# Kernel tuning notes

Measured on AMD Instinct MI355X. Metric: run time of the kernel, lower is better.

## Reference

```python
"""One layer of a chunk-causal hybrid streaming-encoder trunk.

Parallel token mixers (multi-scale causal pooling mixer + multi-head latent
attention) share one combined input projection, are projected to D_MODEL,
merged by per-channel sigmoid gates and passed through one output projection.
This is followed by a gated ConvFFN. Both sub-layers use DeepNorm
post-normalisation. 16 learned meta tokens are prepended and dropped at the end.

Inputs:  x (BATCH, SEQ, D_MODEL) float32 plus parameters (per-layer params carry a
         leading DEPTH axis).
Output:  (BATCH, SEQ, D_MODEL)
"""
import jax, jax.numpy as jnp
from jax import lax
import numpy as np

D_MODEL = 1024
BATCH = 8
SEQ = 4096
DEPTH = 1

CHUNK = 64
N_META = 16
POOL_WINDOWS = (2, 4, 8, 16)
POOL_GROUPS = len(POOL_WINDOWS)
D_POOL = D_MODEL // 2
POOL_GW = D_POOL // POOL_GROUPS
N_HEADS = 8
QK_NOPE = 64
QK_ROPE = 32
V_DIM = 64
Q_LORA = 384
KV_LORA = 256
ROPE_THETA = 10000.0
Q_BLOCK = 128
ATTN_SCALE = (QK_NOPE + QK_ROPE) ** -0.5
N_BRANCH = 2
D_FF = 2816
CONV_W = 3
EPS = 1e-6
ALPHA = (2.0 * DEPTH) ** 0.25
BETA = (8.0 * DEPTH) ** -0.25
SPLIT_SIZES = (D_POOL, Q_LORA, KV_LORA, QK_ROPE, N_BRANCH * D_MODEL)
D_IN = sum(SPLIT_SIZES)
SPLIT_POINTS = tuple(int(v) for v in np.cumsum(SPLIT_SIZES)[:-1])


def layer_norm(x, g, b):
    xf = x.astype(jnp.float32)
    mu = jnp.mean(xf, axis=-1, keepdims=True)
    var = jnp.mean(jnp.square(xf - mu), axis=-1, keepdims=True)
    return ((xf - mu) * lax.rsqrt(var + EPS)).astype(x.dtype) * g + b


def rms_norm(x, g):
    xf = x.astype(jnp.float32)
    ms = jnp.mean(jnp.square(xf), axis=-1, keepdims=True)
    return (xf * lax.rsqrt(ms + EPS)).astype(x.dtype) * g


def rope_tables(L, dtype):
    pos = jnp.arange(L, dtype=jnp.float32)
    inv = ROPE_THETA ** (-jnp.arange(0, QK_ROPE, 2, dtype=jnp.float32) / QK_ROPE)
    ang = pos[:, None] * inv[None, :]
    return jnp.cos(ang).astype(dtype), jnp.sin(ang).astype(dtype)


def apply_rope(x, cos, sin):
    x1, x2 = jnp.split(x, 2, axis=-1)
    return jnp.concatenate([x1 * cos - x2 * sin, x2 * cos + x1 * sin], axis=-1)


def multiscale_pool(v, pool_w, pool_scale):
    """Trailing-window means (windows 2/4/8/16 per channel group) minus the token,
    per-group linear map and per-channel scale. v: (B, L, D_POOL)."""
    B, L, _ = v.shape
    vg = v.reshape(B, L, POOL_GROUPS, POOL_GW)
    cs = jnp.cumsum(vg.astype(jnp.float32), axis=1)
    cs0 = jnp.concatenate([jnp.zeros_like(cs[:, :1]), cs], axis=1)
    t = jnp.arange(L)
    means = []
    for g, w in enumerate(POOL_WINDOWS):
        upper = cs0[:, 1:, g]
        lower = cs0[:, jnp.maximum(t + 1 - w, 0), g]
        cnt = jnp.minimum(t + 1, w).astype(jnp.float32)[None, :, None]
        means.append((upper - lower) / cnt)
    mean = jnp.stack(means, axis=2).astype(v.dtype)
    y = jnp.einsum('blgc,gcd->blgd', mean - vg, pool_w)
    return y.reshape(B, L, D_POOL) * pool_scale


def key_extent(q_last, L):
    """Static number of visible keys for a query block ending at position q_last."""
    c = (q_last - N_META) // CHUNK
    return min(L, N_META + CHUNK * (c + 1))


def mla_attention(c_q, c_kv, k_rope, q_norm_g, w_uq, kv_norm_g, w_uk, w_uv, cos, sin):
    """Multi-head latent attention with block-causal chunk mask.
    c_q: (B,L,Q_LORA), c_kv: (B,L,KV_LORA), k_rope: (B,L,QK_ROPE). Returns (B,L,H*V)."""
    B, L, _ = c_q.shape
    q = jnp.einsum('blr,rhd->blhd', rms_norm(c_q, q_norm_g), w_uq)
    q_nope, q_rope = q[..., :QK_NOPE], q[..., QK_NOPE:]
    q_rope = apply_rope(q_rope, cos[None, :, None, :], sin[None, :, None, :])
    ckv = rms_norm(c_kv, kv_norm_g)
    k_nope = jnp.einsum('blr,rhd->blhd', ckv, w_uk)
    v = jnp.einsum('blr,rhd->blhd', ckv, w_uv)
    k_rope = apply_rope(k_rope, cos[None], sin[None])
    cid = (jnp.arange(L) - N_META) // CHUNK
    neg = jnp.finfo(jnp.float32).min
    outs = []
    for s in range(0, L, Q_BLOCK):
        e = min(s + Q_BLOCK, L)
        ke = key_extent(e - 1, L)
        sc = (jnp.einsum('bqhd,bkhd->bhqk', q_nope[:, s:e], k_nope[:, :ke])
              + jnp.einsum('bqhr,bkr->bhqk', q_rope[:, s:e], k_rope[:, :ke]))
        sc = sc.astype(jnp.float32) * ATTN_SCALE
        mask = cid[s:e, None] >= cid[None, :ke]
        sc = jnp.where(mask[None, None], sc, neg)
        p = jax.nn.softmax(sc, axis=-1).astype(v.dtype)
        outs.append(jnp.einsum('bhqk,bkhd->bqhd', p, v[:, :ke]))
    o = jnp.concatenate(outs, axis=1)
    return o.reshape(B, L, N_HEADS * V_DIM)


def token_mixer(u, w_in, pool_w, pool_scale, p_pool, q_norm_g, w_uq, kv_norm_g, w_uk,
                w_uv, p_mla, b_gate, w_out, cos, sin):
    B, L, _ = u.shape
    z = u @ w_in
    v_pool, c_q, c_kv, k_rope, g_logit = jnp.split(z, SPLIT_POINTS, axis=-1)
    y_pool = multiscale_pool(v_pool, pool_w, pool_scale) @ p_pool
    y_mla = mla_attention(c_q, c_kv, k_rope, q_norm_g, w_uq, kv_norm_g, w_uk, w_uv,
                          cos, sin) @ p_mla
    g = jax.nn.sigmoid(g_logit + b_gate).reshape(B, L, N_BRANCH, D_MODEL)
    merged = g[:, :, 0] * y_pool + g[:, :, 1] * y_mla
    return merged @ w_out


def conv_ffn(h, w_up, conv_w, conv_b, w_down):
    """Gated MLP with causal depthwise conv (width 3) between up-projection and SiLU gate."""
    L = h.shape[1]
    a = h @ w_up
    ap = jnp.pad(a, ((0, 0), (CONV_W - 1, 0), (0, 0)))
    c = ap[:, 0:L] * conv_w[0]
    for k in range(1, CONV_W):
        c = c + ap[:, k:k + L] * conv_w[k]
    c = c + conv_b
    gate, up = jnp.split(c, 2, axis=-1)
    return (jax.nn.silu(gate) * up) @ w_down


def setup_inputs(seed: int = 0) -> dict:
    key = jax.random.key(seed)
    ks = jax.random.split(key, 32)
    f = jnp.float32
    n = lambda k, shape, s: jax.random.normal(k, shape, f) * s
    D = D_MODEL
    return {
        "x": n(ks[0], (BATCH, SEQ, D), 1.0),
        "meta": n(ks[1], (N_META, D), 1.0),
        "ln_in_g": 1.0 + n(ks[2], (D,), 0.02),
        "ln_in_b": n(ks[3], (D,), 0.02),
        "w_in": n(ks[4], (DEPTH, D, D_IN), D ** -0.5),
        "pool_w": n(ks[5], (DEPTH, POOL_GROUPS, POOL_GW, POOL_GW), POOL_GW ** -0.5),
        "pool_scale": 1.0 + n(ks[6], (DEPTH, D_POOL), 0.1),
        "p_pool": n(ks[7], (DEPTH, D_POOL, D), BETA * D_POOL ** -0.5),
        "q_norm_g": 1.0 + n(ks[8], (DEPTH, Q_LORA), 0.02),
        "w_uq": n(ks[9], (DEPTH, Q_LORA, N_HEADS, QK_NOPE + QK_ROPE), Q_LORA ** -0.5),
        "kv_norm_g": 1.0 + n(ks[10], (DEPTH, KV_LORA), 0.02),
        "w_uk": n(ks[11], (DEPTH, KV_LORA, N_HEADS, QK_NOPE), KV_LORA ** -0.5),
        "w_uv": n(ks[12], (DEPTH, KV_LORA, N_HEADS, V_DIM), KV_LORA ** -0.5),
        "p_mla": n(ks[13], (DEPTH, N_HEADS * V_DIM, D), BETA * (N_HEADS * V_DIM) ** -0.5),
        "b_gate": n(ks[14], (DEPTH, N_BRANCH * D), 0.01),
        "w_out": n(ks[15], (DEPTH, D, D), BETA * D ** -0.5),
        "ln1_g": 1.0 + n(ks[16], (DEPTH, D), 0.02),
        "ln1_b": n(ks[17], (DEPTH, D), 0.02),
        "w_ffn_up": n(ks[18], (DEPTH, D, 2 * D_FF), D ** -0.5),
        "ffn_conv_w": n(ks[19], (DEPTH, CONV_W, 2 * D_FF), CONV_W ** -0.5),
        "ffn_conv_b": n(ks[20], (DEPTH, 2 * D_FF), 0.02),
        "w_ffn_down": n(ks[21], (DEPTH, D_FF, D), BETA * D_FF ** -0.5),
        "ln2_g": 1.0 + n(ks[22], (DEPTH, D), 0.02),
        "ln2_b": n(ks[23], (DEPTH, D), 0.02),
    }


def reference(x, meta, ln_in_g, ln_in_b, w_in, pool_w, pool_scale, p_pool, q_norm_g,
              w_uq, kv_norm_g, w_uk, w_uv, p_mla, b_gate, w_out, ln1_g, ln1_b,
              w_ffn_up, ffn_conv_w, ffn_conv_b, w_ffn_down, ln2_g, ln2_b):
    B = x.shape[0]
    h = jnp.concatenate(
        [jnp.broadcast_to(meta[None].astype(x.dtype), (B, N_META, D_MODEL)), x], axis=1)
    L = h.shape[1]
    h = layer_norm(h, ln_in_g, ln_in_b)
    cos, sin = rope_tables(L, h.dtype)
    for i in range(DEPTH):
        t = token_mixer(h, w_in[i], pool_w[i], pool_scale[i], p_pool[i], q_norm_g[i],
                        w_uq[i], kv_norm_g[i], w_uk[i], w_uv[i], p_mla[i], b_gate[i],
                        w_out[i], cos, sin)
        h = layer_norm(ALPHA * h + t, ln1_g[i], ln1_b[i])
        f = conv_ffn(h, w_ffn_up[i], ffn_conv_w[i], ffn_conv_b[i], w_ffn_down[i])
        h = layer_norm(ALPHA * h + f, ln2_g[i], ln2_b[i])
    return h[:, N_META:]
```

## Files before the change

### kernel.hip

```cpp
#include <hip/hip_runtime.h>
#include <hip/hip_cooperative_groups.h>
#include <hip/hip_bf16.h>
#include <cstdio>
#include <cstdint>
#include <cmath>
namespace cg = cooperative_groups;
namespace pg8 {
#define PG8_LAS __attribute__((address_space(3)))
typedef unsigned short bf16_t;
typedef short bf16x8 __attribute__((ext_vector_type(8)));
typedef float f32x4 __attribute__((ext_vector_type(4)));
typedef unsigned u32x4 __attribute__((ext_vector_type(4)));
constexpr int BM = 256, BK = 64, HALF = 128, HTB = HALF * BK * 2  , STAGE_BYTES = 8 * HTB, NXCD = 8, WGM = 8;

__host__ __device__ __forceinline__ int lds_byte(int r, int c) { const int st = (r >> 4) * 2 + (c >> 5), rr = r & 15, cc = c & 31, ob = rr * 64 + cc * 2; return st * 1024 + (ob ^ (((ob >> 9) & 1) << 5)); }
__host__ __device__ __forceinline__ void stage_rc(int b, int& R, int& C) { const int st = b / 1024, sb = b % 1024, swz = sb ^ (((sb >> 9) & 1) << 5); R = (st >> 1) * 16 + swz / 64; C = (st & 1) * 32 + (swz % 64) / 2; }
__host__ __device__ __forceinline__ int perm32(int rho) { const int n = rho >> 4, i = rho & 15; return 8 * (i >> 2) + 4 * n + (i & 3); }

struct Unit { int pm, pn; };
struct Gemm { const bf16_t* A; const bf16_t* Bt; int M, N, K; };

struct StaticOrder {
    int nM, nN, nwg, G, c;
    __host__ __device__ void init(int M, int N, int G_, int c_) { nM = M / BM; nN = N / BM; nwg = nM * nN; G = G_; c = c_; }
    __host__ __device__ bool next(int i, Unit& u) const {
        const long L = (long)i * G + c; if (L >= nwg) return false;
        int wgid = (int)L; { const int q = nwg / NXCD, r = nwg % NXCD, xcd = wgid % NXCD, off = wgid / NXCD; wgid = (xcd < r ? xcd * (q + 1) : r * (q + 1) + (xcd - r) * q) + off; }
        const int nig = WGM * nN, gid = wgid / nig, fm = gid * WGM, gsz = (nM - fm) < WGM ? (nM - fm) : WGM;
        u.pm = fm + ((wgid % nig) % gsz); u.pn = (wgid % nig) / gsz; return true;
    }
    __device__ __forceinline__ void a_ready(const Unit&) const {}
    __device__ __forceinline__ void done(const Unit&) const {}
};

__device__ __forceinline__ unsigned cvt_pk_bf16(float lo, float hi) { unsigned r; asm volatile("v_cvt_pk_bf16_f32 %0, %1, %2" : "=v"(r) : "v"(lo), "v"(hi)); return r; }
typedef float f32x2 __attribute__((ext_vector_type(2)));
__device__ __forceinline__ float bflo(unsigned w) { return __uint_as_float(w << 16); }
__device__ __forceinline__ float bfhi(unsigned w) { return __uint_as_float(w & 0xffff0000u); }
__device__ __forceinline__ float sigm(float x) { return __builtin_amdgcn_rcpf(1.0f + __builtin_amdgcn_exp2f(-1.4426950408889634f * x)); }
__device__ __forceinline__ u32x4 pack8(f32x4 a, f32x4 b) { u32x4 w; w.x = cvt_pk_bf16(a[0], a[1]); w.y = cvt_pk_bf16(a[2], a[3]); w.z = cvt_pk_bf16(b[0], b[1]); w.w = cvt_pk_bf16(b[2], b[3]); return w; }
typedef unsigned u32x2 __attribute__((ext_vector_type(2)));
__device__ __forceinline__ u32x2 pack4(f32x4 a) { u32x2 w; w.x = cvt_pk_bf16(a[0], a[1]); w.y = cvt_pk_bf16(a[2], a[3]); return w; }

struct EpiIn {
    static constexpr bool PERM = true, AFTER_DRAIN = false;
    bf16_t* VP; bf16_t* GATE; bf16_t* LAT; const float* bgate;
    __device__ __forceinline__ void operator()(const f32x4 (&acc)[2][2][4][2], const Unit& u, int wr, int wc, int fr, int fq) const {
        const int row0 = u.pm * BM + wr * 64 + fr;
        bf16_t* base; int ldc, colt; const float* bias = nullptr;
        if (u.pn < 2) { base = VP; ldc = 512; colt = u.pn * 256; }
        else if (u.pn < 10) { base = GATE; ldc = 2048; colt = (u.pn - 2) * 256; bias = bgate; }
        else { base = LAT; ldc = 768; colt = (u.pn - 10) * 256; }
        const int col0 = colt + wc * 32 + 8 * fq;
        f32x4 bv[2][2];
#pragma unroll
        for (int bj = 0; bj < 2; ++bj)
#pragma unroll
            for (int n = 0; n < 2; ++n) bv[bj][n] = bias ? *(const f32x4*)(bias + col0 + bj * HALF + 4 * n) : (f32x4){0.f, 0.f, 0.f, 0.f};
#pragma unroll
        for (int ai = 0; ai < 2; ++ai)
#pragma unroll
            for (int m = 0; m < 4; ++m) { bf16_t* rowp = base + (size_t)(row0 + ai * HALF + m * 16) * ldc + col0;
#pragma unroll
                for (int bj = 0; bj < 2; ++bj) { f32x4 v0 = acc[ai][bj][m][0] + bv[bj][0], v1 = acc[ai][bj][m][1] + bv[bj][1];
                    if (bias) {
#pragma unroll
                        for (int j = 0; j < 4; ++j) { v0[j] = sigm(v0[j]); v1[j] = sigm(v1[j]); } }
                    *(u32x4*)(rowp + bj * HALF) = pack8(v0, v1); } }
    }
};

struct EpiKV {
    static constexpr bool PERM = true, AFTER_DRAIN = false;
    bf16_t* KB; bf16_t* VB; int mode;
    __device__ __forceinline__ void operator()(const f32x4 (&acc)[2][2][4][2], const Unit& u, int wr, int wc, int fr, int fq) const {
        const int row0 = u.pm * BM + wr * 64 + fr;
#pragma unroll
        for (int ai = 0; ai < 2; ++ai)
#pragma unroll
            for (int m = 0; m < 4; ++m) { const size_t row = (size_t)(row0 + ai * HALF + m * 16);
#pragma unroll
                for (int bj = 0; bj < 2; ++bj) { const int c = u.pn * BM + bj * HALF + wc * 32 + 8 * fq;
                    bf16_t* p = mode ? KB + row * 768 + c : ((u.pn < 2) ? KB + row * 768 + (c >> 6) * 96 + (c & 63) : VB + row * 512 + (c - 512));
                    *(u32x4*)p = pack8(acc[ai][bj][m][0], acc[ai][bj][m][1]); } }
    }
};

struct EpiMerge {
    static constexpr bool PERM = true, AFTER_DRAIN = false;
    const bf16_t* GATE; bf16_t* T; int pass;
    __device__ __forceinline__ void operator()(const f32x4 (&acc)[2][2][4][2], const Unit& u, int wr, int wc, int fr, int fq) const {
        const int row0 = u.pm * BM + wr * 64 + fr;
#pragma unroll
        for (int ai = 0; ai < 2; ++ai)
#pragma unroll
            for (int m = 0; m < 4; ++m) { const size_t row = (size_t)(row0 + ai * HALF + m * 16);
#pragma unroll
                for (int bj = 0; bj < 2; ++bj) { const int c = u.pn * BM + bj * HALF + wc * 32 + 8 * fq;
                    const u32x4 g = *(const u32x4*)(GATE + row * 2048 + pass * 1024 + c);
                    f32x4 v0 = acc[ai][bj][m][0], v1 = acc[ai][bj][m][1];
                    v0 = v0 * (f32x4){bflo(g.x), bfhi(g.x), bflo(g.y), bfhi(g.y)}; v1 = v1 * (f32x4){bflo(g.z), bfhi(g.z), bflo(g.w), bfhi(g.w)};
                    bf16_t* p = T + row * 1024 + c;
                    if (pass) { const u32x4 t = *(const u32x4*)p; v0 = v0 + (f32x4){bflo(t.x), bfhi(t.x), bflo(t.y), bfhi(t.y)}; v1 = v1 + (f32x4){bflo(t.z), bfhi(t.z), bflo(t.w), bfhi(t.w)}; }
                    *(u32x4*)p = pack8(v0, v1); } }
    }
};

struct EpiOut {
    static constexpr bool PERM = true, AFTER_DRAIN = false;
    const float* x; const float* meta; const float* stats; const float* g; const float* b; float* out; float* xmeta; float alpha;
    __device__ __forceinline__ void operator()(const f32x4 (&acc)[2][2][4][2], const Unit& u, int wr, int wc, int fr, int fq) const {
        const int row0 = u.pm * BM + wr * 64 + fr;
#pragma unroll
        for (int bj = 0; bj < 2; ++bj) { const int c = u.pn * BM + bj * HALF + wc * 32 + 8 * fq;
            const f32x4 g0 = *(const f32x4*)(g + c), g1 = *(const f32x4*)(g + c + 4), b0 = *(const f32x4*)(b + c), b1 = *(const f32x4*)(b + c + 4);
#pragma unroll
            for (int ai = 0; ai < 2; ++ai)
#pragma unroll
                for (int m = 0; m < 4; ++m) { const int row = row0 + ai * HALF + m * 16;
                    const float* src; float* dst;
                    if (row < 32768) { src = x + (size_t)row * 1024 + c; dst = out + (size_t)row * 1024 + c; }
                    else { const int rr = row - 32768; src = rr < 16 ? meta + (size_t)rr * 1024 + c : nullptr; dst = xmeta + (size_t)rr * 1024 + c; }
                    f32x4 h0 = (f32x4){0.f, 0.f, 0.f, 0.f}, h1 = h0;
                    if (src) { const float mean = stats[2 * row], rstd = stats[2 * row + 1];
                        h0 = (*(const f32x4*)src - mean) * rstd * g0 + b0; h1 = (*(const f32x4*)(src + 4) - mean) * rstd * g1 + b1; }
                    *(f32x4*)dst = h0 * alpha + acc[ai][bj][m][0]; *(f32x4*)(dst + 4) = h1 * alpha + acc[ai][bj][m][1]; }
        }
    }
};

__device__ __forceinline__ float dpp_shr1(float cur, float prev) {
    const int t = __builtin_amdgcn_update_dpp(0, __float_as_int(prev), 0x121, 0xf, 0xf, false);
    return __int_as_float(__builtin_amdgcn_update_dpp(t, __float_as_int(cur), 0x111, 0xf, 0xf, false));
}
__device__ __forceinline__ float dpp_shr2(float cur, float prev) {
    const int t = __builtin_amdgcn_update_dpp(0, __float_as_int(prev), 0x122, 0xf, 0xf, false);
    return __int_as_float(__builtin_amdgcn_update_dpp(t, __float_as_int(cur), 0x112, 0xf, 0xf, false));
}
struct EpiUp {
    static constexpr bool PERM = false, AFTER_DRAIN = false;
    const float* cw; const float* cb; bf16_t* ACT; bf16_t* HALO;
    __device__ __forceinline__ void operator()(const f32x4 (&acc)[2][2][4][2], const Unit& u, int wr, int wc, int fr, int fq) const {
#pragma unroll
        for (int n = 0; n < 2; ++n) {
            const int jcol = u.pn * 128 + wc * 32 + 16 * n + 4 * fq;
            const int dcol = u.pn * 256 + wc * 32 + 16 * n + 4 * fq;
            const f32x4 wg0 = *(const f32x4*)(cw + jcol), wg1 = *(const f32x4*)(cw + 5632 + jcol), wg2 = *(const f32x4*)(cw + 2 * 5632 + jcol), bg = *(const f32x4*)(cb + jcol);
            const f32x4 wu0 = *(const f32x4*)(cw + 2816 + jcol), wu1 = *(const f32x4*)(cw + 5632 + 2816 + jcol), wu2 = *(const f32x4*)(cw + 2 * 5632 + 2816 + jcol), bu = *(const f32x4*)(cb + 2816 + jcol);
#pragma unroll
            for (int ai = 0; ai < 2; ++ai) {
                f32x4 pg = (f32x4){0.f, 0.f, 0.f, 0.f}, pu = pg;
#pragma unroll
                for (int m = 0; m < 4; ++m) {
                    const f32x4 ag = acc[ai][0][m][n], au = acc[ai][1][m][n];
                    f32x4 g1, g2, u1, u2;
#pragma unroll
                    for (int j = 0; j < 4; ++j) { g1[j] = dpp_shr1(ag[j], pg[j]); g2[j] = dpp_shr2(ag[j], pg[j]); u1[j] = dpp_shr1(au[j], pu[j]); u2[j] = dpp_shr2(au[j], pu[j]); }
                    const f32x4 cgv = wg2 * ag + wg1 * g1 + wg0 * g2 + bg, cuv = wu2 * au + wu1 * u1 + wu0 * u2 + bu;
                    f32x4 a;
#pragma unroll
                    for (int j = 0; j < 4; ++j) a[j] = cgv[j] * sigm(cgv[j]) * cuv[j];
                    const int row = u.pm * BM + ai * HALF + wr * 64 + m * 16 + fr;
                    if (!(m == 0 && fr < 2)) *(u32x2*)(ACT + (size_t)row * 2816 + jcol) = pack4(a);
                    if ((m == 0 && fr < 2) || (m == 3 && fr >= 14)) {
                        const int slot = (m == 0) ? fr : fr - 12, g64 = u.pm * 4 + ai * 2 + wr;
                        bf16_t* hp = HALO + ((size_t)g64 * 4 + slot) * 5632 + dcol;
                        *(u32x2*)hp = pack4(ag); *(u32x2*)(hp + 128) = pack4(au);
                    }
                    pg = ag; pu = au;
                }
            }
        }
    }
};

struct EpiDown {
    static constexpr bool PERM = true, AFTER_DRAIN = false;
    float* out; const float* stats; const float* g; const float* b; float alpha;
    __device__ __forceinline__ void operator()(const f32x4 (&acc)[2][2][4][2], const Unit& u, int wr, int wc, int fr, int fq) const {
        const int row0 = u.pm * BM + wr * 64 + fr;
#pragma unroll
        for (int bj = 0; bj < 2; ++bj) { const int c = u.pn * BM + bj * HALF + wc * 32 + 8 * fq;
            const f32x4 g0 = *(const f32x4*)(g + c), g1 = *(const f32x4*)(g + c + 4), b0 = *(const f32x4*)(b + c), b1 = *(const f32x4*)(b + c + 4);
#pragma unroll
            for (int ai = 0; ai < 2; ++ai)
#pragma unroll
                for (int m = 0; m < 4; ++m) { const int row = row0 + ai * HALF + m * 16;
                    float* p = out + (size_t)row * 1024 + c; const float mean = stats[2 * row], rstd = stats[2 * row + 1];
                    const f32x4 h0 = (*(const f32x4*)p - mean) * rstd * g0 + b0, h1 = (*(const f32x4*)(p + 4) - mean) * rstd * g1 + b1;
                    *(f32x4*)p = h0 * alpha + acc[ai][bj][m][0]; *(f32x4*)(p + 4) = h1 * alpha + acc[ai][bj][m][1]; }
        }
    }
};
template <class Epi, class Sched, bool ALIGN_EPI = false, bool SP2 = false>
__device__ __forceinline__ void gemm_phase(PG8_LAS unsigned char* lds, const Gemm g, const Sched& S, const Epi& E) {
    const int tid = threadIdx.x, wid = __builtin_amdgcn_readfirstlane(tid >> 6), lane = tid & 63, wr = wid >> 2, wc = wid & 3, fr = lane & 15, fq = lane >> 4;
    const int K = g.K, nt = K / BK;
    unsigned voffA[2], voffB[2];
#pragma unroll
    for (int i = 0; i < 2; ++i) { int R, C; stage_rc(tid * 16 + i * 8192, R, C); const int Rb = Epi::PERM ? ((R & ~31) + perm32(R & 31)) : R;
        voffA[i] = (unsigned)(R * K + C) * 2u; voffB[i] = (unsigned)(Rb * K + C) * 2u; }
    const size_t kstep = (size_t)(BK * 2);
    const size_t hstep = (size_t)HALF * K * 2;
    const size_t tstep = 2 * hstep;
    const unsigned ldsw = (unsigned)wid * 1024u;
    const int aoff = lds_byte(wr * 64 + fr, fq * 8), boff = lds_byte(wc * 32 + fr, fq * 8);
#define PG8_SA(b, h) (((b) * 2 + (h)) * HTB)
#define PG8_SB(b, h) ((4 + (b) * 2 + (h)) * HTB)
#define PG8_STAGE(bufoff, gbase, voff) do { _Pragma("unroll") for (int _i = 0; _i < 2; ++_i) \
        __builtin_amdgcn_global_load_lds((const unsigned*)((const char*)(gbase) + (voff)[_i]), (PG8_LAS unsigned*)(lds + (bufoff) + ldsw + _i * 8192), 16, 0, 0); } while (0)
#define PG8_LDA(dst, b, h) do { _Pragma("unroll") for (int m = 0; m < 4; ++m) _Pragma("unroll") for (int k = 0; k < 2; ++k) dst[m][k] = *(const PG8_LAS bf16x8*)(lds + PG8_SA(b, h) + aoff + m * 2048 + k * 1024); } while (0)
#define PG8_LDB(dst, b, h) do { _Pragma("unroll") for (int n = 0; n < 2; ++n) _Pragma("unroll") for (int k = 0; k < 2; ++k) dst[n][k] = *(const PG8_LAS bf16x8*)(lds + PG8_SB(b, h) + boff + n * 2048 + k * 1024); } while (0)
#define PG8_MMA(ai, bj, At, Bt) do { __builtin_amdgcn_s_setprio(1); _Pragma("unroll") for (int m = 0; m < 4; ++m) _Pragma("unroll") for (int n = 0; n < 2; ++n) _Pragma("unroll") for (int k = 0; k < 2; ++k) \
        acc[ai][bj][m][n] = __builtin_amdgcn_mfma_f32_16x16x32_bf16(Bt[n][k], At[m][k], acc[ai][bj][m][n], 0, 0, 0); __builtin_amdgcn_s_setprio(0); } while (0)
#define PG8_WAIT_V(n) asm volatile("s_waitcnt vmcnt(" #n ")" ::: "memory")
#define PG8_WAIT_L(n) asm volatile("s_waitcnt lgkmcnt(" #n ")" ::: "memory")
#define PG8_BAR __builtin_amdgcn_s_barrier()
#define PG8_SCHED __builtin_amdgcn_sched_barrier(0)
    Unit cur, nxt; int ui = 0;
    if (!S.next(0, cur)) return;
    f32x4 acc[2][2][4][2];
#pragma unroll
    for (int a = 0; a < 2; ++a)
#pragma unroll
        for (int b = 0; b < 2; ++b)
#pragma unroll
            for (int m = 0; m < 4; ++m)
#pragma unroll
                for (int n = 0; n < 2; ++n) acc[a][b][m][n] = (f32x4){0.f, 0.f, 0.f, 0.f};
    bf16x8 At[4][2], B0[2][2], B1[2][2];
    const char* cA = (const char*)g.A + (size_t)cur.pm * tstep; const char* cB = (const char*)g.Bt + (size_t)cur.pn * tstep;
    S.a_ready(cur);
    if constexpr (SP2) {
        PG8_STAGE(PG8_SB(0, 0), cB, voffB); PG8_STAGE(PG8_SB(0, 1), cB + hstep, voffB); PG8_STAGE(PG8_SA(0, 0), cA, voffA); PG8_STAGE(PG8_SA(0, 1), cA + hstep, voffA);
        if (wr == 1) PG8_BAR;
        PG8_WAIT_V(2); PG8_BAR;
        PG8_STAGE(PG8_SB(1, 0), cB + kstep, voffB); PG8_STAGE(PG8_SA(1, 0), cA + kstep, voffA); PG8_STAGE(PG8_SB(1, 1), cB + hstep + kstep, voffB);
        PG8_WAIT_V(6); PG8_BAR;
    } else {
        PG8_STAGE(PG8_SB(0, 0), cB, voffB); PG8_STAGE(PG8_SA(0, 0), cA, voffA); PG8_STAGE(PG8_SB(0, 1), cB + hstep, voffB); PG8_STAGE(PG8_SA(0, 1), cA + hstep, voffA);
        if (wr == 1) PG8_BAR;
        PG8_WAIT_V(4); PG8_BAR;
        PG8_STAGE(PG8_SB(1, 0), cB + kstep, voffB); PG8_STAGE(PG8_SA(1, 0), cA + kstep, voffA); PG8_STAGE(PG8_SB(1, 1), cB + hstep + kstep, voffB);
        PG8_WAIT_V(6); PG8_BAR;
    }
    for (;;) {
        const bool has_next = S.next(ui + 1, nxt);
        const char* nA = has_next ? (const char*)g.A + (size_t)nxt.pm * tstep : cA; const char* nB = has_next ? (const char*)g.Bt + (size_t)nxt.pn * tstep : cB;
        for (int t = 0; t < nt; t += 2) {
            const bool last = (t == nt - 2);
            const char* a1 = cA + (size_t)(t + 1) * kstep;
            const char* a2 = last ? nA : cA + (size_t)(t + 2) * kstep; const char* b2 = last ? nB : cB + (size_t)(t + 2) * kstep;
            const char* a3 = a2 + kstep; const char* b3 = b2 + kstep;
            if (last && has_next) S.a_ready(nxt);
            if constexpr (SP2) {
            PG8_LDB(B0, 0, 0); PG8_LDB(B1, 0, 1); PG8_SCHED; PG8_LDA(At, 0, 0); PG8_STAGE(PG8_SA(1, 1), a1 + hstep, voffA);
            PG8_WAIT_V(8); PG8_WAIT_L(0); PG8_BAR; PG8_MMA(0, 0, At, B0); PG8_MMA(0, 1, At, B1); PG8_BAR; PG8_SCHED;
            PG8_LDA(At, 0, 1); PG8_STAGE(PG8_SB(0, 0), b2, voffB); PG8_STAGE(PG8_SB(0, 1), b2 + hstep, voffB); PG8_STAGE(PG8_SA(0, 0), a2, voffA);
            PG8_WAIT_V(8); PG8_WAIT_L(0); PG8_BAR; PG8_MMA(1, 0, At, B0); PG8_MMA(1, 1, At, B1); PG8_BAR; PG8_SCHED;
            PG8_LDB(B0, 1, 0); PG8_LDB(B1, 1, 1); PG8_SCHED; PG8_LDA(At, 1, 0); PG8_STAGE(PG8_SA(0, 1), a2 + hstep, voffA);
            PG8_WAIT_V(8); PG8_WAIT_L(0); PG8_BAR; PG8_MMA(0, 0, At, B0); PG8_MMA(0, 1, At, B1); PG8_BAR; PG8_SCHED;
            PG8_LDA(At, 1, 1); PG8_STAGE(PG8_SB(1, 0), b3, voffB); PG8_STAGE(PG8_SB(1, 1), b3 + hstep, voffB); PG8_STAGE(PG8_SA(1, 0), a3, voffA);
            PG8_WAIT_V(8); PG8_WAIT_L(0); PG8_BAR; PG8_MMA(1, 0, At, B0); PG8_MMA(1, 1, At, B1); PG8_BAR; PG8_SCHED;
            } else {
            PG8_LDB(B0, 0, 0); PG8_SCHED; PG8_LDA(At, 0, 0); PG8_STAGE(PG8_SA(1, 1), a1 + hstep, voffA);
            PG8_WAIT_L(8); PG8_BAR; PG8_WAIT_L(0); PG8_MMA(0, 0, At, B0); PG8_BAR; PG8_SCHED;
            PG8_LDB(B1, 0, 1); PG8_STAGE(PG8_SB(0, 0), b2, voffB);
            PG8_BAR; PG8_WAIT_L(0); PG8_MMA(0, 1, At, B1); PG8_BAR;
            PG8_LDA(At, 0, 1); PG8_STAGE(PG8_SA(0, 0), a2, voffA);
            PG8_BAR; PG8_WAIT_L(0); PG8_MMA(1, 0, At, B0); PG8_BAR; PG8_SCHED;
            PG8_STAGE(PG8_SB(0, 1), b2 + hstep, voffB);
            PG8_WAIT_V(6); PG8_BAR; PG8_MMA(1, 1, At, B1); PG8_BAR;
            PG8_LDB(B0, 1, 0); PG8_SCHED; PG8_LDA(At, 1, 0); PG8_STAGE(PG8_SA(0, 1), a2 + hstep, voffA);
            PG8_WAIT_L(8); PG8_BAR; PG8_WAIT_L(0); PG8_MMA(0, 0, At, B0); PG8_BAR; PG8_SCHED;
            PG8_LDB(B1, 1, 1); PG8_STAGE(PG8_SB(1, 0), b3, voffB);
            PG8_BAR; PG8_WAIT_L(0); PG8_MMA(0, 1, At, B1); PG8_BAR;
            PG8_LDA(At, 1, 1); PG8_STAGE(PG8_SA(1, 0), a3, voffA);
            PG8_BAR; PG8_WAIT_L(0); PG8_MMA(1, 0, At, B0); PG8_BAR; PG8_SCHED;
            PG8_STAGE(PG8_SB(1, 1), b3 + hstep, voffB);
            PG8_WAIT_V(6); PG8_BAR; PG8_MMA(1, 1, At, B1); PG8_BAR;
            }
        }
        if constexpr (ALIGN_EPI) { if (wr == 0) PG8_BAR; }
        if constexpr (!Epi::AFTER_DRAIN) { E(acc, cur, wr, wc, fr, fq); S.done(cur); }
        if (!has_next) break;
#pragma unroll
        for (int a = 0; a < 2; ++a)
#pragma unroll
            for (int b = 0; b < 2; ++b)
#pragma unroll
                for (int m = 0; m < 4; ++m)
#pragma unroll
                    for (int n = 0; n < 2; ++n) acc[a][b][m][n] = (f32x4){0.f, 0.f, 0.f, 0.f};
        cur = nxt; cA = nA; cB = nB; ++ui;
        if constexpr (ALIGN_EPI) { if (wr == 1) PG8_BAR; }
    }
    PG8_WAIT_V(0);
    if constexpr (!ALIGN_EPI) { if (wr == 0) PG8_BAR; }
    PG8_BAR;
    if constexpr (Epi::AFTER_DRAIN) { E.fused(acc, cur, wr, wc, fr, fq, lds, wid, lane); S.done(cur); }
#undef PG8_SA
#undef PG8_SB
#undef PG8_STAGE
#undef PG8_LDA
#undef PG8_LDB
#undef PG8_MMA
#undef PG8_WAIT_V
#undef PG8_WAIT_L
#undef PG8_BAR
#undef PG8_SCHED
}
}
namespace att {
using bf16=__hip_bfloat16;
using bf16x8=__attribute__((ext_vector_type(8)))short;
using s16x4=__attribute__((ext_vector_type(4)))short;
using f32x16=__attribute__((ext_vector_type(16)))float;
using u32x4=__attribute__((ext_vector_type(4)))unsigned;
__device__ __forceinline__ int crow(int r,int hi){return (r&3)+8*(r>>2)+4*hi;}
#define SBAR() __builtin_amdgcn_sched_barrier(0)
__device__ __forceinline__ void glds16(const void*gsrc,unsigned lds_dst){unsigned keep;
  asm volatile("s_mov_b32 %0, m0\n\ts_mov_b32 m0, %2\n\ts_nop 0\n\tglobal_load_lds_dwordx4 %1, off\n\ts_mov_b32 m0, %0":"=&s"(keep):"v"(gsrc),"s"(lds_dst):"memory");}
__device__ __forceinline__ float max3f(float a,float b,float c){float r;asm("v_max3_f32 %0, %1, %2, %3":"=v"(r):"v"(a),"v"(b),"v"(c));return r;}
__device__ __forceinline__ float max2f(float a,float b){float r;asm("v_max_f32_e32 %0, %1, %2":"=v"(r):"v"(a),"v"(b));return r;}
__device__ __forceinline__ float fadd_s(float a,float b){float r;asm("v_add_f32_e32 %0, %1, %2":"=v"(r):"v"(a),"v"(b));return r;}
__device__ __forceinline__ float fsub_s(float a,float b){float r;asm("v_sub_f32_e32 %0, %1, %2":"=v"(r):"v"(a),"v"(b));return r;}
typedef float f32x2_t __attribute__((ext_vector_type(2))); typedef __bf16 bf16x2_t __attribute__((ext_vector_type(2)));
__device__ __forceinline__ unsigned cvtpk_s(float lo,float hi){f32x2_t v={lo,hi};bf16x2_t b=__builtin_convertvector(v,bf16x2_t);return __builtin_bit_cast(unsigned,b);}
typedef __attribute__((address_space(3))) const char* lds_cptr;
typedef short v4i16_t __attribute__((ext_vector_type(4)));
__device__ __forceinline__ float rowmax(const f32x16&p0,const f32x16&p1){
  float a=max3f(p0[0],p0[1],p1[0]),b=max3f(p0[2],p0[3],p1[1]);a=max3f(a,p1[2],p1[3]);
  #pragma unroll
  for(int r=4;r<16;r+=4){a=max3f(a,p0[r],p0[r+1]);b=max3f(b,p0[r+2],p0[r+3]);a=max3f(a,p1[r],p1[r+1]);b=max3f(b,p1[r+2],p1[r+3]);}
  const float m=max2f(a,b);
  auto rr=__builtin_amdgcn_permlane32_swap(__float_as_uint(m),__float_as_uint(m),false,false);
  return max2f(__uint_as_float(rr[0]),__uint_as_float(rr[1]));
}
__device__ __forceinline__ void pv(f32x16*o,int vb,bf16x8 pa0,bf16x8 pa1,bf16x8 pa2,bf16x8 pa3){
  #pragma unroll
  for(int d0=0;d0<2;++d0){s16x4 lo[4],hi[4];
    #pragma unroll
    for(int ks=0;ks<4;++ks){
      asm volatile("ds_read_b64_tr_b16 %0,%1 offset:%c2":"=&v"(lo[ks]):"v"(vb),"i"(d0*4096+ks*1024):"memory");
      asm volatile("ds_read_b64_tr_b16 %0,%1 offset:%c2":"=&v"(hi[ks]):"v"(vb),"i"(d0*4096+ks*1024+512):"memory");}
    asm volatile("s_waitcnt lgkmcnt(0)":::"memory");SBAR();
    #define PK(k) (bf16x8){lo[k][0],lo[k][1],lo[k][2],lo[k][3],hi[k][0],hi[k][1],hi[k][2],hi[k][3]}
    o[d0]=__builtin_amdgcn_mfma_f32_32x32x16_bf16(pa0,PK(0),o[d0],0,0,0);
    o[d0]=__builtin_amdgcn_mfma_f32_32x32x16_bf16(pa1,PK(1),o[d0],0,0,0);
    o[d0]=__builtin_amdgcn_mfma_f32_32x32x16_bf16(pa2,PK(2),o[d0],0,0,0);
    o[d0]=__builtin_amdgcn_mfma_f32_32x32x16_bf16(pa3,PK(3),o[d0],0,0,0);
    #undef PK
  }
}
constexpr int KSLOT = 12288, VSLOT = 8192;
constexpr int L_K = 0, L_V = 2 * KSLOT, L_WS = L_V + 2 * VSLOT, L_OST = L_WS + 8 * 64 * 4, L_BYTES = L_OST + 8 * 4096;
typedef __attribute__((address_space(3))) float* lds_fptr;
__device__ __forceinline__ void attn_unit(long qrow0, long kvrow0, int h, int NT, int qb4, const bf16* Q, const bf16* __restrict__ K, const bf16* __restrict__ V, bf16* O, const float* rope, char* shm) {
  const int tid = threadIdx.x, lane = tid & 63, r32 = lane & 31, hi = lane >> 5; const int wid = __builtin_amdgcn_readfirstlane(tid >> 6);
  const bf16* Qw = Q + (qrow0 + wid * 32) * 768 + h * 96;
  const unsigned lds0 = (unsigned)(uintptr_t)shm;
  const lds_cptr shm3 = (lds_cptr)shm;
  const lds_fptr wsf = (lds_fptr)(shm3 + L_WS) + wid * 64;
  const bf16* Kh = K + h * 96; const bf16* Vh = V + h * 64;
  const long koff = (long)lane * 768 + wid * 8;
  const long voff = (long)(16 * (wid & 3) + (lane >> 2)) * 512 + (wid >> 2) * 32 + (lane & 3) * 8;
#define ATT_DMA(t, slot) do { const long trow_ = ((t) == 0) ? 32768l : kvrow0 + (long)((t) - 1) * 64; \
    const bf16* kt_ = Kh + trow_ * 768 + koff; \
    glds16(kt_, (unsigned)__builtin_amdgcn_readfirstlane(lds0 + L_K + (slot) * KSLOT + wid * 1024)); \
    if (wid < 4) glds16(kt_ + 64, (unsigned)__builtin_amdgcn_readfirstlane(lds0 + L_K + (slot) * KSLOT + (8 + wid) * 1024)); \
    glds16(Vh + trow_ * 512 + voff, (unsigned)__builtin_amdgcn_readfirstlane(lds0 + L_V + (slot) * VSLOT + wid * 1024)); } while (0)
  ATT_DMA(0, 0);
  bf16x8 qr[6];
#pragma unroll
  for (int d0 = 0; d0 < 6; ++d0) qr[d0] = *reinterpret_cast<const bf16x8*>(&Qw[(long)r32 * 768 + d0 * 16 + hi * 8]);
  {
    const long qrow = qrow0 + wid * 32 + r32; const int pos = (qb4 < 0) ? (int)(qrow - 32768) : (int)(qrow & 4095) + 16;
    const float* rp = rope + ((size_t)pos * 16 + 8 * hi) * 2;
    bf16x8 a = qr[4], b = qr[5];
#pragma unroll
    for (int jj = 0; jj < 4; ++jj) { const __attribute__((ext_vector_type(4))) float cs = *(const __attribute__((ext_vector_type(4))) float*)(rp + 4 * jj);
#pragma unroll
      for (int e = 0; e < 2; ++e) { const int j = 2 * jj + e; const float c = cs[2 * e], sn = cs[2 * e + 1];
        const float x1 = __uint_as_float((unsigned)(unsigned short)a[j] << 16), x2 = __uint_as_float((unsigned)(unsigned short)b[j] << 16);
        const unsigned w = cvtpk_s(x1 * c - x2 * sn, x2 * c + x1 * sn);
        a[j] = (short)(w & 0xffffu); b[j] = (short)(w >> 16); } }
    qr[4] = a; qr[5] = b; }
  const int nvis = (qb4 < 0) ? 1 : 2 + qb4 + (wid >> 1);
  const int vb0 = (int)(lds0 + L_V) + ((lane >> 4) & 1) * 32 + (lane & 3) * 8 + (4 * hi + ((lane & 15) >> 2)) * 64;
  float m_run = -1e30f, l_run = 0.f; f32x16 o[2]; o[0] = f32x16{}; o[1] = f32x16{};
  for (int t = 0; t < NT; ++t) {
    asm volatile("s_waitcnt vmcnt(0) lgkmcnt(0)\n\ts_barrier" ::: "memory");
    if (t + 1 < NT) ATT_DMA(t + 1, (t + 1) & 1);
    if (t < nvis) {
      const int slot = t & 1;
      const lds_cptr kp = shm3 + L_K + slot * KSLOT + hi * 1024 + r32 * 16;
      f32x16 p0 = f32x16{}, p1 = f32x16{};
#pragma unroll
      for (int d0 = 0; d0 < 6; ++d0) {
        const bf16x8 b0 = *(const __attribute__((address_space(3))) bf16x8*)(kp + d0 * 2048);
        const bf16x8 b1 = *(const __attribute__((address_space(3))) bf16x8*)(kp + d0 * 2048 + 512);
        p0 = __builtin_amdgcn_mfma_f32_32x32x16_bf16(b0, qr[d0], p0, 0, 0, 0);
        p1 = __builtin_amdgcn_mfma_f32_32x32x16_bf16(b1, qr[d0], p1, 0, 0, 0);
      }
      if (t == 0) {
#pragma unroll
        for (int r = 0; r < 16; ++r) { if (r >= 8) p0[r] = -1e30f; p1[r] = -1e30f; }
      }
      const float rm = rowmax(p0, p1);
      const float m_new = fmaxf(m_run, rm);
      const float f = __builtin_amdgcn_exp2f(m_run - m_new);
      m_run = m_new;
      float sacc = 0.f;
#pragma unroll
      for (int r = 0; r < 16; ++r) { p0[r] = __builtin_amdgcn_exp2f(p0[r] - m_new); p1[r] = __builtin_amdgcn_exp2f(p1[r] - m_new); sacc += p0[r] + p1[r]; }
      l_run = l_run * f + sacc;
      if (hi == 0) wsf[r32] = f;
      asm volatile("s_waitcnt lgkmcnt(0)" ::: "memory");
#pragma unroll
      for (int r = 0; r < 16; ++r) { const float fr_ = wsf[crow(r, hi)]; o[0][r] *= fr_; o[1][r] *= fr_; }
      u32x4 pw0, pw1, pw2, pw3;
#define PKW(P, B) cvtpk_s(P[B], P[(B) + 1])
      pw0 = (u32x4){PKW(p0, 0), PKW(p0, 2), PKW(p0, 4), PKW(p0, 6)}; pw1 = (u32x4){PKW(p0, 8), PKW(p0, 10), PKW(p0, 12), PKW(p0, 14)};
      pw2 = (u32x4){PKW(p1, 0), PKW(p1, 2), PKW(p1, 4), PKW(p1, 6)}; pw3 = (u32x4){PKW(p1, 8), PKW(p1, 10), PKW(p1, 12), PKW(p1, 14)};
#undef PKW
      SBAR();
      pv(o, vb0 + slot * VSLOT, __builtin_bit_cast(bf16x8, pw0), __builtin_bit_cast(bf16x8, pw1), __builtin_bit_cast(bf16x8, pw2), __builtin_bit_cast(bf16x8, pw3));
    }
  }
#undef ATT_DMA
  { auto rr = __builtin_amdgcn_permlane32_swap(__float_as_uint(l_run), __float_as_uint(l_run), false, false); l_run = __uint_as_float(rr[0]) + __uint_as_float(rr[1]); }
  if (hi == 0) wsf[32 + r32] = l_run;
  asm volatile("s_waitcnt lgkmcnt(0)" ::: "memory");
  float rli[16];
#pragma unroll
  for (int r = 0; r < 16; ++r) rli[r] = __builtin_amdgcn_rcpf(wsf[32 + crow(r, hi)]);
  bf16* Ow = O + (qrow0 + wid * 32) * 512 + h * 64;
  { bf16* stg = (bf16*)(shm + L_OST) + wid * 2048;
#pragma unroll
    for (int r = 0; r < 16; ++r) { const int orow = crow(r, hi);
#pragma unroll
      for (int d0 = 0; d0 < 2; ++d0) stg[orow * 64 + d0 * 32 + r32] = __float2bfloat16(o[d0][r] * rli[r]); }
    asm volatile("s_waitcnt lgkmcnt(0)" ::: "memory");
#pragma unroll
    for (int i = 0; i < 4; ++i) { const int row = i * 8 + (lane >> 3), ch = lane & 7; const u32x4 v = *(const u32x4*)(stg + row * 64 + ch * 8); *(u32x4*)(Ow + (long)row * 512 + ch * 8) = v; } }
  asm volatile("s_waitcnt lgkmcnt(0)\n\ts_barrier" ::: "memory");
}
#undef SBAR
}
constexpr int NWAVES = 8;
constexpr int MR = 32768;
constexpr int MP = 33024;
constexpr int DMODEL = 1024, DPOOL = 512, QLORA = 384, KVLORA = 256, DFF = 2816;
constexpr float LN_EPS = 1e-6f;
constexpr float ALPHA = 1.189207115002721f;
constexpr float QSCALE = 0.10206207261596575f * 1.4426950408889634f;
constexpr size_t MiB = 1u << 20;
constexpr size_t WS_STATS0 = 0, WS_STATS1 = 512 * 1024, WS_ROPE = 1 * MiB, WS_XMETA = 2 * MiB, WS_AMETA = 3 * MiB;
constexpr size_t WS_WIN = 4 * MiB, WS_WPP = WS_WIN + 13 * MiB / 2, WS_WUQ = WS_WPP + MiB, WS_WUKV = WS_WUQ + MiB, WS_PMLA = WS_WUKV + MiB / 2, WS_WOUT = WS_PMLA + MiB, WS_WUP = WS_WOUT + 2 * MiB, WS_WDOWN = WS_WUP + 11 * MiB;
static_assert(WS_WDOWN + 6 * MiB <= 36 * MiB, "weights");
constexpr size_t WS_A = 36 * MiB, WS_G = 101 * MiB, WS_VP = 231 * MiB, WS_LAT = 264 * MiB, WS_DP = 313 * MiB, WS_CQN = 346 * MiB, WS_CKVN = 371 * MiB, WS_KB = 388 * MiB, WS_VB = 437 * MiB, WS_HALO = 470 * MiB, WS_END = 493 * MiB;
constexpr size_t WS_ACT = WS_G;

#define GAS __attribute__((address_space(1)))
#define LAS __attribute__((address_space(3)))
typedef unsigned short bf16;
typedef unsigned v4u __attribute__((ext_vector_type(4)));
typedef unsigned v2u __attribute__((ext_vector_type(2)));
typedef float f32x4 __attribute__((ext_vector_type(4)));
typedef float f32x2 __attribute__((ext_vector_type(2)));
#define LDS_WAIT() asm volatile("s_waitcnt lgkmcnt(0)" ::: "memory")
__device__ __forceinline__ unsigned f2bf(float f) { unsigned u = __builtin_bit_cast(unsigned, f); return (u + 0x7fffu + ((u >> 16) & 1u)) >> 16; }
__device__ __forceinline__ unsigned pk2(float lo, float hi) { return f2bf(lo) | (f2bf(hi) << 16); }
__device__ __forceinline__ float blo(unsigned w) { return __uint_as_float(w << 16); }
__device__ __forceinline__ float bhi(unsigned w) { return __uint_as_float(w & 0xffff0000u); }
__device__ __forceinline__ float wave_sum(float v) {
#pragma unroll
    for (int o = 1; o < 64; o <<= 1) v += __shfl_xor(v, o);
    return v;
}

struct Args { const float* in[24]; float* out; unsigned char* ws; int ph_lo, ph_hi; };

__device__ __forceinline__ int remap_col(int mode, int n0) {
    if (mode == 1) return n0 < 512 ? n0 : (n0 < 1184 ? n0 + 2048 : n0 - 672);
    if (mode == 2) { const int j = n0 < 2816 ? n0 : n0 - 2816; return (j >> 7) * 256 + (j & 127) + (n0 < 2816 ? 0 : 128); }
    return n0;
}
__device__ __forceinline__ void p0_transpose_item(const float* W, int K, int N, bf16* WT, int row_off, int mode, LAS float* scr, int item, int lane) {
    const int nblk = N / 32, kb = item / nblk, nb = item % nblk, k0 = 64 * kb, n0 = 32 * nb;
#pragma unroll 8
    for (int i = 0; i < 32; ++i) { const int kk = 2 * i + (lane >> 5); scr[kk * 33 + (lane & 31)] = W[(size_t)(k0 + kk) * N + n0 + (lane & 31)]; }
    LDS_WAIT(); asm volatile("" ::: "memory");
    const int c = lane & 7; const int d0 = row_off + remap_col(mode, n0);
#pragma unroll
    for (int j = 0; j < 4; ++j) { const int n = (lane >> 3) + 8 * j; const LAS float* s = scr + (8 * c) * 33 + n;
        v4u o; o.x = pk2(s[0 * 33], s[1 * 33]); o.y = pk2(s[2 * 33], s[3 * 33]); o.z = pk2(s[4 * 33], s[5 * 33]); o.w = pk2(s[6 * 33], s[7 * 33]);
        *(GAS v4u*)(WT + (size_t)(d0 + n) * K + k0 + 8 * c) = o; }
    LDS_WAIT(); asm volatile("" ::: "memory");
}

__device__ __forceinline__ void ln_row(const float* src, const float* g, const float* b, bf16* obf, float* of32, float* st, int lane) {
    const f32x4* xr = (const f32x4*)src + lane;
    f32x4 v[4]; float s = 0.f;
#pragma unroll
    for (int j = 0; j < 4; ++j) { v[j] = xr[64 * j]; s += (v[j].x + v[j].y) + (v[j].z + v[j].w); }
    const float mean = wave_sum(s) * (1.f / 1024.f); float s2 = 0.f;
#pragma unroll
    for (int j = 0; j < 4; ++j) { v[j] = v[j] - mean; s2 += (v[j].x * v[j].x + v[j].y * v[j].y) + (v[j].z * v[j].z + v[j].w * v[j].w); }
    const float rstd = 1.f / sqrtf(wave_sum(s2) * (1.f / 1024.f) + LN_EPS);
    if (st && lane == 0) { st[0] = mean; st[1] = rstd; }
#pragma unroll
    for (int j = 0; j < 4; ++j) { const f32x4 gg = ((const f32x4*)g)[lane + 64 * j], bb = ((const f32x4*)b)[lane + 64 * j]; const f32x4 y = v[j] * rstd * gg + bb;
        if (obf) ((unsigned long long*)obf)[lane + 64 * j] = (unsigned long long)pk2(y.x, y.y) | ((unsigned long long)pk2(y.z, y.w) << 32);
        if (of32) ((f32x4*)of32)[lane + 64 * j] = y; }
}

__global__ void __launch_bounds__(NWAVES * 64, 2) mk_fwd(Args args) {
    extern __shared__ __attribute__((aligned(16))) unsigned char lds[];
    cg::grid_group grid = cg::this_grid();
    const int tid = threadIdx.x, lane = tid & 63, wave = __builtin_amdgcn_readfirstlane(tid >> 6);
    const int G = gridDim.x, bx = blockIdx.x;
    const int vcu = (G % 8 == 0) ? (bx % 8) * (G / 8) + bx / 8 : bx;
    const int gw = vcu * NWAVES + wave, NGW = G * NWAVES;
    unsigned char* ws = args.ws;
    const float* x = args.in[0]; const float* meta = args.in[1];
    float* stats0 = (float*)(ws + WS_STATS0); float* stats1 = (float*)(ws + WS_STATS1); float* rope = (float*)(ws + WS_ROPE);
    float* xmeta = (float*)(ws + WS_XMETA); float* ameta = (float*)(ws + WS_AMETA);
    bf16* WIN = (bf16*)(ws + WS_WIN); bf16* WPP = (bf16*)(ws + WS_WPP); bf16* WUQ = (bf16*)(ws + WS_WUQ); bf16* WUKV = (bf16*)(ws + WS_WUKV);
    bf16* PMLA = (bf16*)(ws + WS_PMLA); bf16* WOUT = (bf16*)(ws + WS_WOUT); bf16* WUP = (bf16*)(ws + WS_WUP); bf16* WDOWN = (bf16*)(ws + WS_WDOWN);
    bf16* BA = (bf16*)(ws + WS_A); bf16* GATE = (bf16*)(ws + WS_G); bf16* VP = (bf16*)(ws + WS_VP); bf16* LAT = (bf16*)(ws + WS_LAT);
    bf16* DP = (bf16*)(ws + WS_DP); bf16* CQN = (bf16*)(ws + WS_CQN); bf16* CKVN = (bf16*)(ws + WS_CKVN); bf16* KB = (bf16*)(ws + WS_KB); bf16* VB = (bf16*)(ws + WS_VB);
    bf16* HALO = (bf16*)(ws + WS_HALO); bf16* ACT = (bf16*)(ws + WS_ACT);
    bf16* QB = LAT; bf16* OB = VP;
    const int lo = args.ph_lo, hi = args.ph_hi;
#ifndef PHMASK
#define PHMASK 0xfff
#endif
#define IN(k) (((PHMASK >> (k)) & 1) && lo <= (k) && (k) < hi)
#define SEAM(k) do { if (IN(k) && IN((k) + 1)) grid.sync(); } while (0)
    LAS unsigned char* ldsl = (LAS unsigned char*)lds;

    if (IN(0)) {
        LAS float* scr = (LAS float*)(ldsl + wave * 16384);
        constexpr int I_IN = 16 * 101, I_UQ = 6 * 24, I_UK = 4 * 16, I_PM = 8 * 32, I_OUT = 16 * 32, I_UP = 16 * 176, I_DN = 44 * 32;
        constexpr int NITEMS = I_IN + I_UQ + 2 * I_UK + I_PM + I_OUT + I_UP + I_DN;
        for (int it = gw; it < NITEMS; it += NGW) {
            int r = it;
            if (r < I_UP) { p0_transpose_item(args.in[18], 1024, 5632, WUP, 0, 2, scr, r, lane); continue; } r -= I_UP;
            if (r < I_IN) { p0_transpose_item(args.in[4], 1024, 3232, WIN, 0, 1, scr, r, lane); continue; } r -= I_IN;
            if (r < I_DN) { p0_transpose_item(args.in[21], 2816, 1024, WDOWN, 0, 0, scr, r, lane); continue; } r -= I_DN;
            if (r < I_OUT) { p0_transpose_item(args.in[15], 1024, 1024, WOUT, 0, 0, scr, r, lane); continue; } r -= I_OUT;
            if (r < I_PM) { p0_transpose_item(args.in[13], 512, 1024, PMLA, 0, 0, scr, r, lane); continue; } r -= I_PM;
            if (r < I_UQ) { p0_transpose_item(args.in[9], 384, 768, WUQ, 0, 0, scr, r, lane); continue; } r -= I_UQ;
            if (r < I_UK) { p0_transpose_item(args.in[11], 256, 512, WUKV, 0, 0, scr, r, lane); continue; } r -= I_UK;
            p0_transpose_item(args.in[12], 256, 512, WUKV, 512, 0, scr, r, lane);
        }
        for (int i = gw * 64 + lane; i < 12288; i += NGW * 64) ((v4u*)(WIN + (size_t)3232 * 1024))[i] = (v4u){0u, 0u, 0u, 0u};
        for (int it = gw; it < 2048; it += NGW) {
            const int k = it >> 2, nq = it & 3, g = k >> 7;
            const float* pw = args.in[5] + (size_t)k * 128; const float* ps = args.in[6] + g * 128;
            const float* pp = args.in[7] + (size_t)(g * 128) * 1024 + nq * 256 + lane * 4;
            f32x4 a = (f32x4){0.f, 0.f, 0.f, 0.f};
#pragma unroll 8
            for (int d = 0; d < 128; ++d) { const float w = pw[d] * ps[d]; a += *(const f32x4*)(pp + (size_t)d * 1024) * w; }
            bf16* o = WPP + (size_t)(nq * 256 + lane * 4) * 512 + k;
            o[0] = (bf16)f2bf(a.x); o[512] = (bf16)f2bf(a.y); o[1024] = (bf16)f2bf(a.z); o[1536] = (bf16)f2bf(a.w);
        }
        for (int e = gw * 64 + lane; e < 4112 * 16; e += NGW * 64) {
            const int pos = e >> 4, i = e & 15, a4 = i >> 2, b4 = i & 3;
            double inv = b4 == 0 ? 1.0 : (b4 == 1 ? 0.5623413251903491 : (b4 == 2 ? 0.31622776601683794 : 0.1778279410038923));
            inv *= a4 == 0 ? 1.0 : (a4 == 1 ? 0.1 : (a4 == 2 ? 0.01 : 0.001));
            const float ang = (float)pos * (float)inv;
            const double t = (double)ang * 0.15915494309189535; const float fr_ = (float)(t - __builtin_rint(t));
            rope[2 * e] = __builtin_amdgcn_cosf(fr_); rope[2 * e + 1] = __builtin_amdgcn_sinf(fr_);
        }
        for (int row = gw; row < MP; row += NGW) {
            bf16* orow = BA + (size_t)row * 1024;
            if (row >= MR + 16) { ((unsigned long long*)orow)[lane] = 0ull; ((unsigned long long*)orow)[lane + 64] = 0ull; ((unsigned long long*)orow)[lane + 128] = 0ull; ((unsigned long long*)orow)[lane + 192] = 0ull;
                if (lane == 0) { stats0[2 * row] = 0.f; stats0[2 * row + 1] = 0.f; } continue; }
            const float* src = row < MR ? x + (size_t)row * 1024 : meta + (size_t)(row - MR) * 1024;
            ln_row(src, args.in[2], args.in[3], orow, nullptr, stats0 + 2 * row, lane);
        }
    }
    SEAM(0);

    if (IN(1)) {
        pg8::Gemm g{BA, WIN, MP, 3328, 1024}; pg8::StaticOrder S; S.init(MP, 3328, G, bx);
        pg8::EpiIn E{VP, GATE, LAT, args.in[14]};
        pg8::gemm_phase<pg8::EpiIn, pg8::StaticOrder, true, true>(ldsl, g, S, E);
    }
    SEAM(1);

    if (IN(2)) {
        for (int row = gw; row < MP; row += NGW) {
            v4u* dp = (v4u*)(DP + (size_t)row * 512) + lane;
            unsigned* cq = (unsigned*)(CQN + (size_t)row * 384) + lane; unsigned* ck = (unsigned*)(CKVN + (size_t)row * 256) + lane;
            v2u* kr = (v2u*)(KB + (size_t)row * 768 + (lane >> 3) * 96 + 64 + 4 * (lane & 7));
            if (row >= MR + 16) { *dp = (v4u){0u, 0u, 0u, 0u}; cq[0] = 0u; cq[64] = 0u; cq[128] = 0u; ck[0] = 0u; ck[64] = 0u; *kr = (v2u){0u, 0u}; continue; }
            const bool ismeta = row >= MR; const int s = ismeta ? row - MR : (row & 4095); const int pos = ismeta ? s : s + 16;
            { const int w = 2 << (lane >> 4);
              const v4u c = *((const v4u*)(VP + (size_t)row * 512) + lane);
              float sm[8] = {blo(c.x), bhi(c.x), blo(c.y), bhi(c.y), blo(c.z), bhi(c.z), blo(c.w), bhi(c.w)};
              float cur[8];
#pragma unroll
              for (int j = 0; j < 8; ++j) cur[j] = sm[j];
#pragma unroll
              for (int i = 1; i < 16; ++i) {
                  if (i < w && (!ismeta || s - i >= 0)) {
                      const int sr = (s - i >= 0) ? row - i : MR + 16 + (s - i);
                      const v4u q = *((const v4u*)(VP + (size_t)sr * 512) + lane);
                      sm[0] += blo(q.x); sm[1] += bhi(q.x); sm[2] += blo(q.y); sm[3] += bhi(q.y); sm[4] += blo(q.z); sm[5] += bhi(q.z); sm[6] += blo(q.w); sm[7] += bhi(q.w);
                  }
              }
              const int cnt = ismeta ? (s + 1 < w ? s + 1 : w) : w; const float ic = 1.0f / (float)cnt;
              v4u o; o.x = pk2(sm[0] * ic - cur[0], sm[1] * ic - cur[1]); o.y = pk2(sm[2] * ic - cur[2], sm[3] * ic - cur[3]);
              o.z = pk2(sm[4] * ic - cur[4], sm[5] * ic - cur[5]); o.w = pk2(sm[6] * ic - cur[6], sm[7] * ic - cur[7]);
              *dp = o; }
            { const unsigned* lq = (const unsigned*)(LAT + (size_t)row * 768) + lane;
              const unsigned q0 = lq[0], q1 = lq[64], q2 = lq[128], k0 = lq[192], k1 = lq[256];
              float ssq = blo(q0) * blo(q0) + bhi(q0) * bhi(q0) + blo(q1) * blo(q1) + bhi(q1) * bhi(q1) + blo(q2) * blo(q2) + bhi(q2) * bhi(q2);
              float ssk = blo(k0) * blo(k0) + bhi(k0) * bhi(k0) + blo(k1) * blo(k1) + bhi(k1) * bhi(k1);
              const float rq = QSCALE / sqrtf(wave_sum(ssq) * (1.f / 384.f) + LN_EPS), rk = 1.f / sqrtf(wave_sum(ssk) * (1.f / 256.f) + LN_EPS);
              const f32x2* gq = (const f32x2*)args.in[8] + lane; const f32x2* gk = (const f32x2*)args.in[10] + lane;
              cq[0] = pk2(blo(q0) * rq * gq[0].x, bhi(q0) * rq * gq[0].y); cq[64] = pk2(blo(q1) * rq * gq[64].x, bhi(q1) * rq * gq[64].y); cq[128] = pk2(blo(q2) * rq * gq[128].x, bhi(q2) * rq * gq[128].y);
              ck[0] = pk2(blo(k0) * rk * gk[0].x, bhi(k0) * rk * gk[0].y); ck[64] = pk2(blo(k1) * rk * gk[64].x, bhi(k1) * rk * gk[64].y); }
            { const bf16* lr = LAT + (size_t)row * 768 + 640; const int e = lane & 31, i = e & 15;
              const float x1 = __uint_as_float((unsigned)lr[i] << 16), x2 = __uint_as_float((unsigned)lr[i + 16] << 16);
              const float c = rope[((size_t)pos * 16 + i) * 2], sn = rope[((size_t)pos * 16 + i) * 2 + 1];
              const float val = e < 16 ? x1 * c - x2 * sn : x2 * c + x1 * sn;
              const int e0 = 4 * (lane & 7);
              const float v0 = __shfl(val, e0), v1 = __shfl(val, e0 + 1), v2 = __shfl(val, e0 + 2), v3 = __shfl(val, e0 + 3);
              *kr = (v2u){pk2(v0, v1), pk2(v2, v3)}; }
        }
    }
    SEAM(2);

    if (IN(3)) {
#ifndef PHSUB
#define PHSUB 3
#endif
        if (PHSUB & 1) { pg8::Gemm g{CQN, WUQ, MP, 768, 384}; pg8::StaticOrder S; S.init(MP, 768, G, bx);
          pg8::EpiKV E{QB, QB, 1};
          pg8::gemm_phase<pg8::EpiKV, pg8::StaticOrder, true, true>(ldsl, g, S, E); }
        if (PHSUB & 2) { pg8::Gemm g{CKVN, WUKV, MP, 1024, 256}; pg8::StaticOrder S; S.init(MP, 1024, G, bx);
          pg8::EpiKV E{KB, VB, 0};
          pg8::gemm_phase<pg8::EpiKV, pg8::StaticOrder, true, true>(ldsl, g, S, E); }
    }
    SEAM(3);

    if (IN(4)) {
        for (int u = vcu; u < 1032; u += G) {
            if (u < 1024) { const int i = u >> 8, v = u & 255, bh = v >> 2, s = v & 3; const int qb = (i == 0) ? s : (i == 1) ? 7 - s : (i == 2) ? 8 + s : 15 - s; const int b = bh >> 3, h = bh & 7;
                att::attn_unit((long)b * 4096 + qb * 256, (long)b * 4096, h, 4 * qb + 5, 4 * qb, (const att::bf16*)QB, (const att::bf16*)KB, (const att::bf16*)VB, (att::bf16*)OB, rope, (char*)lds); }
            else att::attn_unit(32768l, 0l, u - 1024, 1, -1, (const att::bf16*)QB, (const att::bf16*)KB, (const att::bf16*)VB, (att::bf16*)OB, rope, (char*)lds);
        }
    }
    SEAM(4);

    if (IN(5)) {
        { pg8::Gemm g{DP, WPP, MP, 1024, 512}; pg8::StaticOrder S; S.init(MP, 1024, G, bx);
          pg8::EpiMerge E{GATE, BA, 0};
          pg8::gemm_phase<pg8::EpiMerge, pg8::StaticOrder, true, true>(ldsl, g, S, E); }
        { pg8::Gemm g{OB, PMLA, MP, 1024, 512}; pg8::StaticOrder S; S.init(MP, 1024, G, bx);
          pg8::EpiMerge E{GATE, BA, 1};
          pg8::gemm_phase<pg8::EpiMerge, pg8::StaticOrder, true, true>(ldsl, g, S, E); }
    }
    SEAM(5);

    if (IN(6)) {
        pg8::Gemm g{BA, WOUT, MP, 1024, 1024}; pg8::StaticOrder S; S.init(MP, 1024, G, bx);
        pg8::EpiOut E{x, meta, stats0, args.in[2], args.in[3], args.out, xmeta, ALPHA};
        pg8::gemm_phase<pg8::EpiOut, pg8::StaticOrder, true, true>(ldsl, g, S, E);
    }
    SEAM(6);

    if (IN(7)) {
        for (int it = gw; it < 352; it += NGW) {
            const int cb = it >> 2, ks = it & 3; const int n = cb * 64 + lane;
            float hv[2][4];
#pragma unroll
            for (int j = 0; j < 2; ++j) {
                const float* src = xmeta + (size_t)(14 + j) * 1024;
                const f32x4* xr = (const f32x4*)src + lane; f32x4 v[4]; float s = 0.f;
#pragma unroll
                for (int q = 0; q < 4; ++q) { v[q] = xr[64 * q]; s += (v[q].x + v[q].y) + (v[q].z + v[q].w); }
                const float mean = wave_sum(s) * (1.f / 1024.f); float s2 = 0.f;
#pragma unroll
                for (int q = 0; q < 4; ++q) { v[q] = v[q] - mean; s2 += (v[q].x * v[q].x + v[q].y * v[q].y) + (v[q].z * v[q].z + v[q].w * v[q].w); }
                const float rstd = 1.f / sqrtf(wave_sum(s2) * (1.f / 1024.f) + LN_EPS);
#pragma unroll
                for (int q = 0; q < 4; ++q) { const int k = ks * 256 + q * 64 + lane; hv[j][q] = (src[k] - mean) * rstd * args.in[16][k] + args.in[17][k]; }
            }
            float a14 = 0.f, a15 = 0.f;
            const float* wp = args.in[18] + (size_t)(ks * 256) * 5632 + n;
#pragma unroll
            for (int q = 0; q < 4; ++q)
#pragma unroll 8
                for (int l = 0; l < 64; ++l) { const float w = wp[(size_t)(q * 64 + l) * 5632];
                    a14 += __shfl(hv[0][q], l) * w; a15 += __shfl(hv[1][q], l) * w; }
            ameta[(size_t)(ks * 2 + 0) * 5632 + n] = a14; ameta[(size_t)(ks * 2 + 1) * 5632 + n] = a15;
        }
        for (int row = gw; row < MR; row += NGW)
            ln_row(args.out + (size_t)row * 1024, args.in[16], args.in[17], BA + (size_t)row * 1024, nullptr, stats1 + 2 * row, lane);
    }
    SEAM(7);

    if (IN(8)) {
        pg8::Gemm g{BA, WUP, MR, 5632, 1024}; pg8::StaticOrder S; S.init(MR, 5632, G, bx);
        pg8::EpiUp E{args.in[19], args.in[20], ACT, HALO};
        pg8::gemm_phase<pg8::EpiUp, pg8::StaticOrder, true, true>(ldsl, g, S, E);
    }
    SEAM(8);

    if (IN(9)) {
        const float* cw = args.in[19]; const float* cb = args.in[20];
        for (int it = gw; it < 1024 * 44; it += NGW) {
            const int cbk = it % 44, ri = it / 44, g64 = ri >> 1, r = ri & 1;
            const int j = cbk * 64 + lane;
            const int dg = (j >> 7) * 256 + (j & 127), du = dg + 128;
            const int row = g64 * 64 + r; const int s = row & 4095;
            const bf16* hb = HALO + (size_t)g64 * 4 * 5632; const bf16* hp = hb - 4 * 5632;
            float a0g, a0u, a1g, a1u, a2g, a2u;
#define HL(p, slot, col) __uint_as_float((unsigned)(p)[(size_t)(slot) * 5632 + (col)] << 16)
#define AM(jr, col) (ameta[(size_t)(0 * 2 + (jr)) * 5632 + (col)] + ameta[(size_t)(1 * 2 + (jr)) * 5632 + (col)] + ameta[(size_t)(2 * 2 + (jr)) * 5632 + (col)] + ameta[(size_t)(3 * 2 + (jr)) * 5632 + (col)])
            a0g = HL(hb, r, dg); a0u = HL(hb, r, du);
            if (r == 0) {
                if (s == 0) { a1g = AM(1, j); a1u = AM(1, 2816 + j); a2g = AM(0, j); a2u = AM(0, 2816 + j); }
                else { a1g = HL(hp, 3, dg); a1u = HL(hp, 3, du); a2g = HL(hp, 2, dg); a2u = HL(hp, 2, du); }
            } else {
                a1g = HL(hb, 0, dg); a1u = HL(hb, 0, du);
                if (s == 1) { a2g = AM(1, j); a2u = AM(1, 2816 + j); }
                else { a2g = HL(hp, 3, dg); a2u = HL(hp, 3, du); }
            }
#undef HL
#undef AM
            const float cgv = cw[j] * a2g + cw[5632 + j] * a1g + cw[2 * 5632 + j] * a0g + cb[j];
            const float cuv = cw[2816 + j] * a2u + cw[5632 + 2816 + j] * a1u + cw[2 * 5632 + 2816 + j] * a0u + cb[2816 + j];
            const float a = cgv * pg8::sigm(cgv) * cuv;
            ACT[(size_t)row * 2816 + j] = (bf16)f2bf(a);
        }
    }
    SEAM(9);

    if (IN(10)) {
        pg8::Gemm g{ACT, WDOWN, MR, 1024, 2816}; pg8::StaticOrder S; S.init(MR, 1024, G, bx);
        pg8::EpiDown E{args.out, stats1, args.in[16], args.in[17], ALPHA};
        pg8::gemm_phase<pg8::EpiDown, pg8::StaticOrder, true, true>(ldsl, g, S, E);
    }
    SEAM(10);

    if (IN(11)) {
        for (int row = gw; row < MR; row += NGW)
            ln_row(args.out + (size_t)row * 1024, args.in[22], args.in[23], nullptr, args.out + (size_t)row * 1024, nullptr, lane);
    }
#undef IN
#undef SEAM
}

constexpr int LDS_BYTES = 147456;
constexpr int NPHASES = 12;
#ifndef MK_SPLIT
#define MK_SPLIT 0
#endif
extern "C" void kernel_launch(void* const* d_in, const int* in_sizes, int n_in, void* d_out, int out_size, void* d_ws, size_t ws_size, hipStream_t stream) {
    static int grid = 0;
    if (grid == 0) {
        if (n_in != 24 || out_size != MR * 1024 || ws_size < WS_END) { fprintf(stderr, "kernel_launch: unexpected shapes: n_in %d out %d ws %zu\n", n_in, out_size, ws_size); grid = -1; return; }
        int dev = 0, cus = 0, per_cu = 0;
        (void)hipGetDevice(&dev); (void)hipDeviceGetAttribute(&cus, hipDeviceAttributeMultiprocessorCount, dev);
        if (hipFuncSetAttribute((const void*)mk_fwd, hipFuncAttributeMaxDynamicSharedMemorySize, LDS_BYTES) != hipSuccess) { fprintf(stderr, "kernel_launch: hipFuncSetAttribute failed\n"); grid = -1; return; }
        if (hipOccupancyMaxActiveBlocksPerMultiprocessor(&per_cu, (const void*)mk_fwd, NWAVES * 64, LDS_BYTES) != hipSuccess || per_cu < 1) { fprintf(stderr, "kernel_launch: occupancy query says %d blocks per CU\n", per_cu); (void)hipGetLastError(); per_cu = 1; }
        grid = cus * 1;
        if (grid <= 0) grid = 256;
    }
    if (grid < 0) return;
    Args a{};
    for (int i = 0; i < 24; ++i) a.in[i] = (const float*)d_in[i];
    a.out = (float*)d_out; a.ws = (unsigned char*)d_ws;
#if MK_SPLIT
    for (int p = 0; p < NPHASES; ++p) { a.ph_lo = p; a.ph_hi = p + 1; hipLaunchKernelGGL(mk_fwd, dim3(grid), dim3(NWAVES * 64), LDS_BYTES, stream, a); }
#else
    a.ph_lo = 0; a.ph_hi = NPHASES;
    void* kargs[] = {&a};
    hipError_t e = hipLaunchCooperativeKernel((const void*)mk_fwd, dim3(grid), dim3(NWAVES * 64), kargs, LDS_BYTES, stream);
    if (e != hipSuccess) fprintf(stderr, "kernel_launch: cooperative launch failed: %s (grid %d)\n", hipGetErrorString(e), grid);
#endif
}
```

Measured before the change: 1.956 ms.

## Replace grid.sync with hierarchical per-XCD barrier and vectorize elementwise phases

Swaps the cooperative-groups grid sync between phases for a custom two-level atomic barrier: blocks first count per XCD, then one leader per XCD meets at a top-level counter, with a spin timeout. LayerNorm passes now process two rows per wave for more loads in flight. The conv-FFN gating phase is vectorized to eight columns per lane with 128-bit loads and stores, the meta-token up-projection is split into finer slices, and the pooling loop is made branch-free. Debug knobs (DUPMASK, XSYNC) are added for repeating phases. The hand-rolled barrier risks subtle memory-ordering bugs, and the one-time grid.sync and barrier-counter reset add fixed cost.

```diff
diff --git a/kernel.hip b/kernel.hip
--- a/kernel.hip
+++ b/kernel.hip
@@ -21,9 +21,10 @@
 struct Gemm { const bf16_t* A; const bf16_t* Bt; int M, N, K; };
 
 struct StaticOrder {
-    int nM, nN, nwg, G, c;
-    __host__ __device__ void init(int M, int N, int G_, int c_) { nM = M / BM; nN = N / BM; nwg = nM * nN; G = G_; c = c_; }
-    __host__ __device__ bool next(int i, Unit& u) const {
+    int nM, nN, nwg, G, c, cnt, rep;
+    __host__ __device__ __forceinline__ void init(int M, int N, int G_, int c_, int rep_ = 1) { nM = M / BM; nN = N / BM; nwg = nM * nN; G = G_; c = c_; cnt = c < nwg ? (nwg - c + G - 1) / G : 0; rep = rep_; }
+    __host__ __device__ __forceinline__ bool next(int i, Unit& u) const {
+        if (i >= cnt) { i -= cnt; if (rep < 2 || i >= cnt) return false; }
         const long L = (long)i * G + c; if (L >= nwg) return false;
         int wgid = (int)L; { const int q = nwg / NXCD, r = nwg % NXCD, xcd = wgid % NXCD, off = wgid / NXCD; wgid = (xcd < r ? xcd * (q + 1) : r * (q + 1) + (xcd - r) * q) + off; }
         const int nig = WGM * nN, gid = wgid / nig, fm = gid * WGM, gsz = (nM - fm) < WGM ? (nM - fm) : WGM;
@@ -456,6 +457,7 @@
 constexpr float ALPHA = 1.189207115002721f;
 constexpr float QSCALE = 0.10206207261596575f * 1.4426950408889634f;
 constexpr size_t MiB = 1u << 20;
+constexpr size_t WS_BAR = 896 * 1024;
 constexpr size_t WS_STATS0 = 0, WS_STATS1 = 512 * 1024, WS_ROPE = 1 * MiB, WS_XMETA = 2 * MiB, WS_AMETA = 3 * MiB;
 constexpr size_t WS_WIN = 4 * MiB, WS_WPP = WS_WIN + 13 * MiB / 2, WS_WUQ = WS_WPP + MiB, WS_WUKV = WS_WUQ + MiB, WS_PMLA = WS_WUKV + MiB / 2, WS_WOUT = WS_PMLA + MiB, WS_WUP = WS_WOUT + 2 * MiB, WS_WDOWN = WS_WUP + 11 * MiB;
 static_assert(WS_WDOWN + 6 * MiB <= 36 * MiB, "weights");
@@ -480,6 +482,73 @@
     return v;
 }
 
+#define XB_TMO      128
+#define XB_XCNT(j)  (256  + 64 * (j))
+#define XB_XSUB(j)  (1280 + 64 * (j))
+#define XB_XGEN(j)  (2304 + 64 * (j))
+#define XB_TOP      3328
+#define XB_TOPGEN   3392
+#define XCD_BAR_WORDS 3456
+#define XB_SPIN_CAP (1u << 18)
+
+__device__ __forceinline__ unsigned xb_ld(unsigned* p)              { return __hip_atomic_load(p, __ATOMIC_RELAXED, __HIP_MEMORY_SCOPE_AGENT); }
+__device__ __forceinline__ unsigned xb_add(unsigned* p, unsigned v) { return __hip_atomic_fetch_add(p, v, __ATOMIC_RELAXED, __HIP_MEMORY_SCOPE_AGENT); }
+__device__ __forceinline__ unsigned xb_xcc_id() { return (unsigned)__builtin_amdgcn_s_getreg((3 << 11) | 20) & 0xFu; }
+#define XB_SPIN(cond, bar) do { unsigned _sp = 0; while (cond) { __builtin_amdgcn_s_sleep(1); \
+    if ((++_sp & 255u) == 0u) { if (xb_ld(&(bar)[XB_TMO])) break; if (_sp > XB_SPIN_CAP) { atomicAdd(&(bar)[XB_TMO], 1u); break; } } } } while (0)
+
+struct XcdBarrier {
+    unsigned* bar; unsigned x;
+    volatile LAS unsigned* st;
+};
+
+__device__ __forceinline__ XcdBarrier xcd_barrier_post(unsigned* bar, volatile LAS unsigned* st) {
+    XcdBarrier b; b.bar = bar; b.x = xb_xcc_id(); b.st = st;
+    if (threadIdx.x == 0) (void)xb_add(&bar[XB_XCNT(b.x)], 1u);
+    return b;
+}
+__device__ __forceinline__ void xcd_barrier_complete(unsigned* bar, unsigned x, unsigned& nloc, unsigned& nx) {
+    const unsigned G = gridDim.x * gridDim.y * gridDim.z;
+    unsigned sum, cnt, mine, sp = 0u;
+    for (;;) {
+        sum = 0u; cnt = 0u; mine = 0u;
+#pragma unroll
+        for (unsigned j = 0; j < 16; ++j) { const unsigned c = xb_ld(&bar[XB_XCNT(j)]); sum += c; cnt += (c > 0u) ? 1u : 0u; mine = (j == x) ? c : mine; }
+        if (sum == G) break;
+        __builtin_amdgcn_s_sleep(1);
+        if ((++sp & 255u) == 0u) { if (xb_ld(&bar[XB_TMO])) break; if (sp > XB_SPIN_CAP) { atomicAdd(&bar[XB_TMO], 1u); break; } }
+    }
+    nloc = mine > 0u ? mine : 1u; nx = cnt > 0u ? cnt : 1u;
+}
+
+__device__ __forceinline__ void xcd_barrier(const XcdBarrier& b) {
+    asm volatile("s_waitcnt vmcnt(0)" ::: "memory");
+    __syncthreads();
+    if (threadIdx.x == 0) {
+        unsigned* bar = b.bar;
+        __builtin_amdgcn_s_waitcnt(0);
+        unsigned nloc = b.st[0], nx = b.st[1];
+        if (nloc == 0u) { xcd_barrier_complete(bar, b.x, nloc, nx); b.st[0] = nloc; b.st[1] = nx; }
+        const unsigned old = xb_add(&bar[XB_XSUB(b.x)], 1u);
+        const unsigned gen = old / nloc;
+        if (old + 1u == (gen + 1u) * nloc) {
+            __builtin_amdgcn_fence(__ATOMIC_RELEASE, "agent");
+            asm volatile("s_waitcnt vmcnt(0)" ::: "memory");
+            const unsigned og = xb_add(&bar[XB_TOP], 1u);
+            const unsigned tg = og / nx;
+            if (og + 1u == (tg + 1u) * nx) xb_add(&bar[XB_TOPGEN], 1u);
+            else XB_SPIN(xb_ld(&bar[XB_TOPGEN]) == tg, bar);
+            __builtin_amdgcn_fence(__ATOMIC_ACQUIRE, "agent");
+            xb_add(&bar[XB_XGEN(b.x)], 1u);
+            asm volatile("s_waitcnt vmcnt(0)" ::: "memory");
+        } else {
+            XB_SPIN(xb_ld(&bar[XB_XGEN(b.x)]) == gen, bar);
+            __builtin_amdgcn_fence(__ATOMIC_ACQUIRE, "agent");
+            asm volatile("s_waitcnt vmcnt(0)" ::: "memory");
+        }
+    }
+    __syncthreads();
+}
 struct Args { const float* in[24]; float* out; unsigned char* ws; int ph_lo, ph_hi; };
 
 __device__ __forceinline__ int remap_col(int mode, int n0) {
@@ -514,6 +583,25 @@
     for (int j = 0; j < 4; ++j) { const f32x4 gg = ((const f32x4*)g)[lane + 64 * j], bb = ((const f32x4*)b)[lane + 64 * j]; const f32x4 y = v[j] * rstd * gg + bb;
         if (obf) ((unsigned long long*)obf)[lane + 64 * j] = (unsigned long long)pk2(y.x, y.y) | ((unsigned long long)pk2(y.z, y.w) << 32);
         if (of32) ((f32x4*)of32)[lane + 64 * j] = y; }
+}
+
+__device__ __forceinline__ void ln_row2(const float* s0, const float* s1, const float* g, const float* b, bf16* ob0, bf16* ob1, float* of0, float* of1, float* st0, float* st1, int lane) {
+    const f32x4* x0 = (const f32x4*)s0 + lane; const f32x4* x1 = (const f32x4*)s1 + lane;
+    f32x4 v[4], w[4]; float sa = 0.f, sb = 0.f;
+#pragma unroll
+    for (int j = 0; j < 4; ++j) { v[j] = x0[64 * j]; w[j] = x1[64 * j]; }
+#pragma unroll
+    for (int j = 0; j < 4; ++j) { sa += (v[j].x + v[j].y) + (v[j].z + v[j].w); sb += (w[j].x + w[j].y) + (w[j].z + w[j].w); }
+    const float ma = wave_sum(sa) * (1.f / 1024.f), mb = wave_sum(sb) * (1.f / 1024.f); float qa = 0.f, qb = 0.f;
+#pragma unroll
+    for (int j = 0; j < 4; ++j) { v[j] = v[j] - ma; w[j] = w[j] - mb; qa += (v[j].x * v[j].x + v[j].y * v[j].y) + (v[j].z * v[j].z + v[j].w * v[j].w); qb += (w[j].x * w[j].x + w[j].y * w[j].y) + (w[j].z * w[j].z + w[j].w * w[j].w); }
+    const float ra = 1.f / sqrtf(wave_sum(qa) * (1.f / 1024.f) + LN_EPS), rb = 1.f / sqrtf(wave_sum(qb) * (1.f / 1024.f) + LN_EPS);
+    if (st0 && lane == 0) { st0[0] = ma; st0[1] = ra; st1[0] = mb; st1[1] = rb; }
+#pragma unroll
+    for (int j = 0; j < 4; ++j) { const f32x4 gg = ((const f32x4*)g)[lane + 64 * j], bb = ((const f32x4*)b)[lane + 64 * j]; const f32x4 y = v[j] * ra * gg + bb, z = w[j] * rb * gg + bb;
+        if (ob0) { ((unsigned long long*)ob0)[lane + 64 * j] = (unsigned long long)pk2(y.x, y.y) | ((unsigned long long)pk2(y.z, y.w) << 32);
+                   ((unsigned long long*)ob1)[lane + 64 * j] = (unsigned long long)pk2(z.x, z.y) | ((unsigned long long)pk2(z.z, z.w) << 32); }
+        if (of0) { ((f32x4*)of0)[lane + 64 * j] = y; ((f32x4*)of1)[lane + 64 * j] = z; } }
 }
 
 __global__ void __launch_bounds__(NWAVES * 64, 2) mk_fwd(Args args) {
@@ -524,24 +612,53 @@
     const int vcu = (G % 8 == 0) ? (bx % 8) * (G / 8) + bx / 8 : bx;
     const int gw = vcu * NWAVES + wave, NGW = G * NWAVES;
     unsigned char* ws = args.ws;
-    const float* x = args.in[0]; const float* meta = args.in[1];
-    float* stats0 = (float*)(ws + WS_STATS0); float* stats1 = (float*)(ws + WS_STATS1); float* rope = (float*)(ws + WS_ROPE);
-    float* xmeta = (float*)(ws + WS_XMETA); float* ameta = (float*)(ws + WS_AMETA);
-    bf16* WIN = (bf16*)(ws + WS_WIN); bf16* WPP = (bf16*)(ws + WS_WPP); bf16* WUQ = (bf16*)(ws + WS_WUQ); bf16* WUKV = (bf16*)(ws + WS_WUKV);
-    bf16* PMLA = (bf16*)(ws + WS_PMLA); bf16* WOUT = (bf16*)(ws + WS_WOUT); bf16* WUP = (bf16*)(ws + WS_WUP); bf16* WDOWN = (bf16*)(ws + WS_WDOWN);
-    bf16* BA = (bf16*)(ws + WS_A); bf16* GATE = (bf16*)(ws + WS_G); bf16* VP = (bf16*)(ws + WS_VP); bf16* LAT = (bf16*)(ws + WS_LAT);
-    bf16* DP = (bf16*)(ws + WS_DP); bf16* CQN = (bf16*)(ws + WS_CQN); bf16* CKVN = (bf16*)(ws + WS_CKVN); bf16* KB = (bf16*)(ws + WS_KB); bf16* VB = (bf16*)(ws + WS_VB);
-    bf16* HALO = (bf16*)(ws + WS_HALO); bf16* ACT = (bf16*)(ws + WS_ACT);
-    bf16* QB = LAT; bf16* OB = VP;
+#define XIN (args.in[0])
+#define METAIN (args.in[1])
+#define stats0 ((float*)(ws + WS_STATS0))
+#define stats1 ((float*)(ws + WS_STATS1))
+#define rope ((float*)(ws + WS_ROPE))
+#define xmeta ((float*)(ws + WS_XMETA))
+#define ameta ((float*)(ws + WS_AMETA))
+#define WIN ((bf16*)(ws + WS_WIN))
+#define WPP ((bf16*)(ws + WS_WPP))
+#define WUQ ((bf16*)(ws + WS_WUQ))
+#define WUKV ((bf16*)(ws + WS_WUKV))
+#define PMLA ((bf16*)(ws + WS_PMLA))
+#define WOUT ((bf16*)(ws + WS_WOUT))
+#define WUP ((bf16*)(ws + WS_WUP))
+#define WDOWN ((bf16*)(ws + WS_WDOWN))
+#define BA ((bf16*)(ws + WS_A))
+#define GATE ((bf16*)(ws + WS_G))
+#define VP ((bf16*)(ws + WS_VP))
+#define LAT ((bf16*)(ws + WS_LAT))
+#define DP ((bf16*)(ws + WS_DP))
+#define CQN ((bf16*)(ws + WS_CQN))
+#define CKVN ((bf16*)(ws + WS_CKVN))
+#define KB ((bf16*)(ws + WS_KB))
+#define VB ((bf16*)(ws + WS_VB))
+#define HALO ((bf16*)(ws + WS_HALO))
+#define ACT ((bf16*)(ws + WS_ACT))
+#define QB LAT
+#define OB VP
     const int lo = args.ph_lo, hi = args.ph_hi;
 #ifndef PHMASK
 #define PHMASK 0xfff
 #endif
 #define IN(k) (((PHMASK >> (k)) & 1) && lo <= (k) && (k) < hi)
-#define SEAM(k) do { if (IN(k) && IN((k) + 1)) grid.sync(); } while (0)
+#ifndef DUPMASK
+#define DUPMASK 0
+#endif
+#ifndef XSYNC
+#define XSYNC 0
+#endif
+#define REP(k) for (int rep_ = 0; rep_ < 1 + ((DUPMASK >> (k)) & 1); ++rep_)
+#define SEAM(k) do { if (IN(k) && IN((k) + 1)) xcd_barrier(bar); } while (0)
     LAS unsigned char* ldsl = (LAS unsigned char*)lds;
-
-    if (IN(0)) {
+    if (tid < 16) ((volatile LAS unsigned*)(ldsl + 131072 + 64))[tid] = 0u;
+    if (bx == 0) for (int i = tid; i < XCD_BAR_WORDS; i += NWAVES * 64) __hip_atomic_store((unsigned*)(ws + WS_BAR) + i, 0u, __ATOMIC_RELAXED, __HIP_MEMORY_SCOPE_AGENT);
+    __syncthreads();
+
+    if (IN(0)) REP(0) {
         LAS float* scr = (LAS float*)(ldsl + wave * 16384);
         constexpr int I_IN = 16 * 101, I_UQ = 6 * 24, I_UK = 4 * 16, I_PM = 8 * 32, I_OUT = 16 * 32, I_UP = 16 * 176, I_DN = 44 * 32;
         constexpr int NITEMS = I_IN + I_UQ + 2 * I_UK + I_PM + I_OUT + I_UP + I_DN;
@@ -562,7 +679,7 @@
             const float* pw = args.in[5] + (size_t)k * 128; const float* ps = args.in[6] + g * 128;
             const float* pp = args.in[7] + (size_t)(g * 128) * 1024 + nq * 256 + lane * 4;
             f32x4 a = (f32x4){0.f, 0.f, 0.f, 0.f};
-#pragma unroll 8
+#pragma unroll 32
             for (int d = 0; d < 128; ++d) { const float w = pw[d] * ps[d]; a += *(const f32x4*)(pp + (size_t)d * 1024) * w; }
             bf16* o = WPP + (size_t)(nq * 256 + lane * 4) * 512 + k;
             o[0] = (bf16)f2bf(a.x); o[512] = (bf16)f2bf(a.y); o[1024] = (bf16)f2bf(a.z); o[1536] = (bf16)f2bf(a.w);
@@ -575,24 +692,30 @@
             const double t = (double)ang * 0.15915494309189535; const float fr_ = (float)(t - __builtin_rint(t));
             rope[2 * e] = __builtin_amdgcn_cosf(fr_); rope[2 * e + 1] = __builtin_amdgcn_sinf(fr_);
         }
-        for (int row = gw; row < MP; row += NGW) {
-            bf16* orow = BA + (size_t)row * 1024;
-            if (row >= MR + 16) { ((unsigned long long*)orow)[lane] = 0ull; ((unsigned long long*)orow)[lane + 64] = 0ull; ((unsigned long long*)orow)[lane + 128] = 0ull; ((unsigned long long*)orow)[lane + 192] = 0ull;
-                if (lane == 0) { stats0[2 * row] = 0.f; stats0[2 * row + 1] = 0.f; } continue; }
-            const float* src = row < MR ? x + (size_t)row * 1024 : meta + (size_t)(row - MR) * 1024;
-            ln_row(src, args.in[2], args.in[3], orow, nullptr, stats0 + 2 * row, lane);
-        }
-    }
-    SEAM(0);
+        for (int row = gw; row < MR + 16; row += 2 * NGW) {
+            const int r1 = row + NGW < MR + 16 ? row + NGW : row;
+            const float* s0 = row < MR ? XIN + (size_t)row * 1024 : METAIN + (size_t)(row - MR) * 1024;
+            const float* s1 = r1 < MR ? XIN + (size_t)r1 * 1024 : METAIN + (size_t)(r1 - MR) * 1024;
+            ln_row2(s0, s1, args.in[2], args.in[3], BA + (size_t)row * 1024, BA + (size_t)r1 * 1024, nullptr, nullptr, stats0 + 2 * row, stats0 + 2 * r1, lane);
+        }
+        for (int row = MR + 16 + gw; row < MP; row += NGW) {
+            unsigned long long* orow = (unsigned long long*)(BA + (size_t)row * 1024);
+            orow[lane] = 0ull; orow[lane + 64] = 0ull; orow[lane + 128] = 0ull; orow[lane + 192] = 0ull;
+            if (lane == 0) { stats0[2 * row] = 0.f; stats0[2 * row + 1] = 0.f; }
+        }
+    }
+    XcdBarrier bar; bar.bar = (unsigned*)(ws + WS_BAR); bar.x = 0; bar.st = (volatile LAS unsigned*)(ldsl + 131072 + 64);
+    if (IN(0) && IN(1)) { grid.sync(); bar = xcd_barrier_post((unsigned*)(ws + WS_BAR), (volatile LAS unsigned*)(ldsl + 131072 + 64)); }
+    for (int xs_ = 0; xs_ < XSYNC; ++xs_) xcd_barrier(bar);
 
     if (IN(1)) {
-        pg8::Gemm g{BA, WIN, MP, 3328, 1024}; pg8::StaticOrder S; S.init(MP, 3328, G, bx);
+        pg8::Gemm g{BA, WIN, MP, 3328, 1024}; pg8::StaticOrder S; S.init(MP, 3328, G, bx, 1 + ((DUPMASK >> 1) & 1));
         pg8::EpiIn E{VP, GATE, LAT, args.in[14]};
         pg8::gemm_phase<pg8::EpiIn, pg8::StaticOrder, true, true>(ldsl, g, S, E);
     }
     SEAM(1);
 
-    if (IN(2)) {
+    if (IN(2)) REP(2) {
         for (int row = gw; row < MP; row += NGW) {
             v4u* dp = (v4u*)(DP + (size_t)row * 512) + lane;
             unsigned* cq = (unsigned*)(CQN + (size_t)row * 384) + lane; unsigned* ck = (unsigned*)(CKVN + (size_t)row * 256) + lane;
@@ -607,11 +730,11 @@
               for (int j = 0; j < 8; ++j) cur[j] = sm[j];
 #pragma unroll
               for (int i = 1; i < 16; ++i) {
-                  if (i < w && (!ismeta || s - i >= 0)) {
-                      const int sr = (s - i >= 0) ? row - i : MR + 16 + (s - i);
-                      const v4u q = *((const v4u*)(VP + (size_t)sr * 512) + lane);
-                      sm[0] += blo(q.x); sm[1] += bhi(q.x); sm[2] += blo(q.y); sm[3] += bhi(q.y); sm[4] += blo(q.z); sm[5] += bhi(q.z); sm[6] += blo(q.w); sm[7] += bhi(q.w);
-                  }
+                  const bool ok = i < w && (!ismeta || s - i >= 0);
+                  const int sr = !ok ? row : ((s - i >= 0) ? row - i : MR + 16 + (s - i));
+                  v4u q = *((const v4u*)(VP + (size_t)sr * 512) + lane);
+                  if (!ok) q = (v4u){0u, 0u, 0u, 0u};
+                  sm[0] += blo(q.x); sm[1] += bhi(q.x); sm[2] += blo(q.y); sm[3] += bhi(q.y); sm[4] += blo(q.z); sm[5] += bhi(q.z); sm[6] += blo(q.w); sm[7] += bhi(q.w);
               }
               const int cnt = ismeta ? (s + 1 < w ? s + 1 : w) : w; const float ic = 1.0f / (float)cnt;
               v4u o; o.x = pk2(sm[0] * ic - cur[0], sm[1] * ic - cur[1]); o.y = pk2(sm[2] * ic - cur[2], sm[3] * ic - cur[3]);
@@ -640,16 +763,16 @@
 #ifndef PHSUB
 #define PHSUB 3
 #endif
-        if (PHSUB & 1) { pg8::Gemm g{CQN, WUQ, MP, 768, 384}; pg8::StaticOrder S; S.init(MP, 768, G, bx);
+        if (PHSUB & 1) { pg8::Gemm g{CQN, WUQ, MP, 768, 384}; pg8::StaticOrder S; S.init(MP, 768, G, bx, 1 + ((DUPMASK >> 3) & 1));
           pg8::EpiKV E{QB, QB, 1};
           pg8::gemm_phase<pg8::EpiKV, pg8::StaticOrder, true, true>(ldsl, g, S, E); }
-        if (PHSUB & 2) { pg8::Gemm g{CKVN, WUKV, MP, 1024, 256}; pg8::StaticOrder S; S.init(MP, 1024, G, bx);
+        if (PHSUB & 2) { pg8::Gemm g{CKVN, WUKV, MP, 1024, 256}; pg8::StaticOrder S; S.init(MP, 1024, G, bx, 1 + ((DUPMASK >> 3) & 1));
           pg8::EpiKV E{KB, VB, 0};
           pg8::gemm_phase<pg8::EpiKV, pg8::StaticOrder, true, true>(ldsl, g, S, E); }
     }
     SEAM(3);
 
-    if (IN(4)) {
+    if (IN(4)) REP(4) {
         for (int u = vcu; u < 1032; u += G) {
             if (u < 1024) { const int i = u >> 8, v = u & 255, bh = v >> 2, s = v & 3; const int qb = (i == 0) ? s : (i == 1) ? 7 - s : (i == 2) ? 8 + s : 15 - s; const int b = bh >> 3, h = bh & 7;
                 att::attn_unit((long)b * 4096 + qb * 256, (long)b * 4096, h, 4 * qb + 5, 4 * qb, (const att::bf16*)QB, (const att::bf16*)KB, (const att::bf16*)VB, (att::bf16*)OB, rope, (char*)lds); }
@@ -659,7 +782,7 @@
     SEAM(4);
 
     if (IN(5)) {
-        { pg8::Gemm g{DP, WPP, MP, 1024, 512}; pg8::StaticOrder S; S.init(MP, 1024, G, bx);
+        { pg8::Gemm g{DP, WPP, MP, 1024, 512}; pg8::StaticOrder S; S.init(MP, 1024, G, bx, 1 + ((DUPMASK >> 5) & 1));
           pg8::EpiMerge E{GATE, BA, 0};
           pg8::gemm_phase<pg8::EpiMerge, pg8::StaticOrder, true, true>(ldsl, g, S, E); }
         { pg8::Gemm g{OB, PMLA, MP, 1024, 512}; pg8::StaticOrder S; S.init(MP, 1024, G, bx);
@@ -669,76 +792,78 @@
     SEAM(5);
 
     if (IN(6)) {
-        pg8::Gemm g{BA, WOUT, MP, 1024, 1024}; pg8::StaticOrder S; S.init(MP, 1024, G, bx);
-        pg8::EpiOut E{x, meta, stats0, args.in[2], args.in[3], args.out, xmeta, ALPHA};
+        pg8::Gemm g{BA, WOUT, MP, 1024, 1024}; pg8::StaticOrder S; S.init(MP, 1024, G, bx, 1 + ((DUPMASK >> 6) & 1));
+        pg8::EpiOut E{XIN, METAIN, stats0, args.in[2], args.in[3], args.out, xmeta, ALPHA};
         pg8::gemm_phase<pg8::EpiOut, pg8::StaticOrder, true, true>(ldsl, g, S, E);
     }
     SEAM(6);
 
-    if (IN(7)) {
-        for (int it = gw; it < 352; it += NGW) {
-            const int cb = it >> 2, ks = it & 3; const int n = cb * 64 + lane;
-            float hv[2][4];
+    if (IN(7)) REP(7) {
+        for (int it = gw; it < 1408; it += NGW) {
+            const int cb = it >> 4, ks = it & 15; const int n = cb * 64 + lane;
+            float hv[2];
 #pragma unroll
             for (int j = 0; j < 2; ++j) {
                 const float* src = xmeta + (size_t)(14 + j) * 1024;
-                const f32x4* xr = (const f32x4*)src + lane; f32x4 v[4]; float s = 0.f;
-#pragma unroll
-                for (int q = 0; q < 4; ++q) { v[q] = xr[64 * q]; s += (v[q].x + v[q].y) + (v[q].z + v[q].w); }
-                const float mean = wave_sum(s) * (1.f / 1024.f); float s2 = 0.f;
+                const f32x4* xr = (const f32x4*)src + lane; f32x4 v[4]; float sacc = 0.f;
+#pragma unroll
+                for (int q = 0; q < 4; ++q) { v[q] = xr[64 * q]; sacc += (v[q].x + v[q].y) + (v[q].z + v[q].w); }
+                const float mean = wave_sum(sacc) * (1.f / 1024.f); float s2 = 0.f;
 #pragma unroll
                 for (int q = 0; q < 4; ++q) { v[q] = v[q] - mean; s2 += (v[q].x * v[q].x + v[q].y * v[q].y) + (v[q].z * v[q].z + v[q].w * v[q].w); }
                 const float rstd = 1.f / sqrtf(wave_sum(s2) * (1.f / 1024.f) + LN_EPS);
-#pragma unroll
-                for (int q = 0; q < 4; ++q) { const int k = ks * 256 + q * 64 + lane; hv[j][q] = (src[k] - mean) * rstd * args.in[16][k] + args.in[17][k]; }
+                const int k = ks * 64 + lane; hv[j] = (src[k] - mean) * rstd * args.in[16][k] + args.in[17][k];
             }
             float a14 = 0.f, a15 = 0.f;
-            const float* wp = args.in[18] + (size_t)(ks * 256) * 5632 + n;
-#pragma unroll
-            for (int q = 0; q < 4; ++q)
-#pragma unroll 8
-                for (int l = 0; l < 64; ++l) { const float w = wp[(size_t)(q * 64 + l) * 5632];
-                    a14 += __shfl(hv[0][q], l) * w; a15 += __shfl(hv[1][q], l) * w; }
+            const float* wp = args.in[18] + (size_t)(ks * 64) * 5632 + n;
+#pragma unroll
+            for (int l = 0; l < 64; ++l) { const float w = wp[(size_t)l * 5632]; a14 += __shfl(hv[0], l) * w; a15 += __shfl(hv[1], l) * w; }
             ameta[(size_t)(ks * 2 + 0) * 5632 + n] = a14; ameta[(size_t)(ks * 2 + 1) * 5632 + n] = a15;
         }
-        for (int row = gw; row < MR; row += NGW)
-            ln_row(args.out + (size_t)row * 1024, args.in[16], args.in[17], BA + (size_t)row * 1024, nullptr, stats1 + 2 * row, lane);
+        for (int row = gw; row < MR; row += 2 * NGW) {
+            const int r1 = row + NGW < MR ? row + NGW : row;
+            ln_row2(args.out + (size_t)row * 1024, args.out + (size_t)r1 * 1024, args.in[16], args.in[17], BA + (size_t)row * 1024, BA + (size_t)r1 * 1024, nullptr, nullptr, stats1 + 2 * row, stats1 + 2 * r1, lane);
+        }
     }
     SEAM(7);
 
     if (IN(8)) {
-        pg8::Gemm g{BA, WUP, MR, 5632, 1024}; pg8::StaticOrder S; S.init(MR, 5632, G, bx);
+        pg8::Gemm g{BA, WUP, MR, 5632, 1024}; pg8::StaticOrder S; S.init(MR, 5632, G, bx, 1 + ((DUPMASK >> 8) & 1));
         pg8::EpiUp E{args.in[19], args.in[20], ACT, HALO};
         pg8::gemm_phase<pg8::EpiUp, pg8::StaticOrder, true, true>(ldsl, g, S, E);
     }
     SEAM(8);
 
-    if (IN(9)) {
+    if (IN(9)) REP(9) {
         const float* cw = args.in[19]; const float* cb = args.in[20];
-        for (int it = gw; it < 1024 * 44; it += NGW) {
-            const int cbk = it % 44, ri = it / 44, g64 = ri >> 1, r = ri & 1;
-            const int j = cbk * 64 + lane;
+        for (int it = gw; it < 5632; it += NGW) {
+            const int idx = it * 64 + lane, ri = idx / 352, c8 = idx - ri * 352, g64 = ri >> 1, r = ri & 1;
+            const int j = c8 * 8;
             const int dg = (j >> 7) * 256 + (j & 127), du = dg + 128;
             const int row = g64 * 64 + r; const int s = row & 4095;
             const bf16* hb = HALO + (size_t)g64 * 4 * 5632; const bf16* hp = hb - 4 * 5632;
-            float a0g, a0u, a1g, a1u, a2g, a2u;
-#define HL(p, slot, col) __uint_as_float((unsigned)(p)[(size_t)(slot) * 5632 + (col)] << 16)
-#define AM(jr, col) (ameta[(size_t)(0 * 2 + (jr)) * 5632 + (col)] + ameta[(size_t)(1 * 2 + (jr)) * 5632 + (col)] + ameta[(size_t)(2 * 2 + (jr)) * 5632 + (col)] + ameta[(size_t)(3 * 2 + (jr)) * 5632 + (col)])
-            a0g = HL(hb, r, dg); a0u = HL(hb, r, du);
+            float a0g[8], a0u[8], a1g[8], a1u[8], a2g[8], a2u[8];
+#define HL8(dst, p, slot, col) do { const v4u q_ = *(const v4u*)((p) + (size_t)(slot) * 5632 + (col)); dst[0] = blo(q_.x); dst[1] = bhi(q_.x); dst[2] = blo(q_.y); dst[3] = bhi(q_.y); dst[4] = blo(q_.z); dst[5] = bhi(q_.z); dst[6] = blo(q_.w); dst[7] = bhi(q_.w); } while (0)
+#define AM8(dst, jr, col) do { _Pragma("unroll") for (int e_ = 0; e_ < 8; ++e_) dst[e_] = 0.f; for (int ks_ = 0; ks_ < 16; ++ks_) { const float* ap_ = ameta + (size_t)(ks_ * 2 + (jr)) * 5632 + (col); _Pragma("unroll") for (int e_ = 0; e_ < 8; ++e_) dst[e_] += ap_[e_]; } } while (0)
+            HL8(a0g, hb, r, dg); HL8(a0u, hb, r, du);
             if (r == 0) {
-                if (s == 0) { a1g = AM(1, j); a1u = AM(1, 2816 + j); a2g = AM(0, j); a2u = AM(0, 2816 + j); }
-                else { a1g = HL(hp, 3, dg); a1u = HL(hp, 3, du); a2g = HL(hp, 2, dg); a2u = HL(hp, 2, du); }
+                if (s == 0) { AM8(a1g, 1, j); AM8(a1u, 1, 2816 + j); AM8(a2g, 0, j); AM8(a2u, 0, 2816 + j); }
+                else { HL8(a1g, hp, 3, dg); HL8(a1u, hp, 3, du); HL8(a2g, hp, 2, dg); HL8(a2u, hp, 2, du); }
             } else {
-                a1g = HL(hb, 0, dg); a1u = HL(hb, 0, du);
-                if (s == 1) { a2g = AM(1, j); a2u = AM(1, 2816 + j); }
-                else { a2g = HL(hp, 3, dg); a2u = HL(hp, 3, du); }
+                HL8(a1g, hb, 0, dg); HL8(a1u, hb, 0, du);
+                if (s == 1) { AM8(a2g, 1, j); AM8(a2u, 1, 2816 + j); }
+                else { HL8(a2g, hp, 3, dg); HL8(a2u, hp, 3, du); }
             }
-#undef HL
-#undef AM
-            const float cgv = cw[j] * a2g + cw[5632 + j] * a1g + cw[2 * 5632 + j] * a0g + cb[j];
-            const float cuv = cw[2816 + j] * a2u + cw[5632 + 2816 + j] * a1u + cw[2 * 5632 + 2816 + j] * a0u + cb[2816 + j];
-            const float a = cgv * pg8::sigm(cgv) * cuv;
-            ACT[(size_t)row * 2816 + j] = (bf16)f2bf(a);
+#undef HL8
+#undef AM8
+            float av[8];
+#pragma unroll
+            for (int e = 0; e < 8; ++e) {
+                const float cgv = cw[j + e] * a2g[e] + cw[5632 + j + e] * a1g[e] + cw[2 * 5632 + j + e] * a0g[e] + cb[j + e];
+                const float cuv = cw[2816 + j + e] * a2u[e] + cw[5632 + 2816 + j + e] * a1u[e] + cw[2 * 5632 + 2816 + j + e] * a0u[e] + cb[2816 + j + e];
+                av[e] = cgv * pg8::sigm(cgv) * cuv; }
+            v4u o; o.x = pk2(av[0], av[1]); o.y = pk2(av[2], av[3]); o.z = pk2(av[4], av[5]); o.w = pk2(av[6], av[7]);
+            *(v4u*)(ACT + (size_t)row * 2816 + j) = o;
         }
     }
     SEAM(9);
@@ -750,12 +875,42 @@
     }
     SEAM(10);
 
-    if (IN(11)) {
-        for (int row = gw; row < MR; row += NGW)
-            ln_row(args.out + (size_t)row * 1024, args.in[22], args.in[23], nullptr, args.out + (size_t)row * 1024, nullptr, lane);
+    if (IN(11)) REP(11) {
+        for (int row = gw; row < MR; row += 2 * NGW) {
+            const int r1 = row + NGW < MR ? row + NGW : row;
+            ln_row2(args.out + (size_t)row * 1024, args.out + (size_t)r1 * 1024, args.in[22], args.in[23], nullptr, nullptr, args.out + (size_t)row * 1024, args.out + (size_t)r1 * 1024, nullptr, nullptr, lane);
+        }
     }
 #undef IN
 #undef SEAM
+#undef XIN
+#undef METAIN
+#undef stats0
+#undef stats1
+#undef rope
+#undef xmeta
+#undef ameta
+#undef WIN
+#undef WPP
+#undef WUQ
+#undef WUKV
+#undef PMLA
+#undef WOUT
+#undef WUP
+#undef WDOWN
+#undef BA
+#undef GATE
+#undef VP
+#undef LAT
+#undef DP
+#undef CQN
+#undef CKVN
+#undef KB
+#undef VB
+#undef HALO
+#undef ACT
+#undef QB
+#undef OB
 }
 
 constexpr int LDS_BYTES = 147456;
```

After: 1.678 ms. 14.3% less time.
